# Performance work log

Hardware: AMD Instinct MI355X
Metric: run time of the kernel (lower is better)

Reference implementation:

```python
"""Hybrid autoregressive decoder block (DEPTH layers, final RMSNorm).

Per layer:
  xn = RMSNorm(h)
  p  = xn @ w_in   (one combined projection; columns split among mLSTM heads,
                    RWKV-7 heads / low-rank inputs, and the two merge gates)
  y_m = mLSTM matrix-memory branch (4 heads, causal conv on q/k, chunkwise-parallel
        exponential-gated recurrence with running-max stabiliser)
  y_r = RWKV-7 time-mix branch (16 heads, token shift, data-dependent decay,
        vector-valued delta-rule state update)
  h  = h + (sig(g_m) * y_m @ P_m + sig(g_r) * y_r @ P_r) @ w_out
  h  = h + PEER(RMSNorm(h))   (product-key retrieval of single-neuron experts)
out = RMSNorm(h)

Input x: (BATCH, SEQ, D_MODEL) float32; per-layer parameters carry a leading DEPTH axis.
Output: (BATCH, SEQ, D_MODEL).
"""
import jax, jax.numpy as jnp
from jax import lax
import numpy as np

D_MODEL = 2048
BATCH = 4
SEQ = 4096
DEPTH = 1

MLSTM_HEADS = 4
MLSTM_DK = 256
MLSTM_DV = 256
MLSTM_CONV = 4
MLSTM_CHUNK = 64
RWKV_HEADS = 16
RWKV_HEAD = 64
RWKV_WIDTH = RWKV_HEADS * RWKV_HEAD
W_LORA = 96
A_LORA = 96
G_LORA = 256
PEER_HEADS = 8
N_KEYS = 128
N_EXPERTS = N_KEYS * N_KEYS
PEER_TOPK = 16
D_KEY = 256
EXPERT_BLOCK = 128
RMS_EPS = 1e-6
GN_EPS = 64e-5
L2_EPS = 1e-12

MLSTM_QK = MLSTM_HEADS * MLSTM_DK
MLSTM_V = MLSTM_HEADS * MLSTM_DV
MLSTM_COLS = 2 * MLSTM_QK + 2 * MLSTM_V + 2 * MLSTM_HEADS
RWKV_COLS = 3 * RWKV_WIDTH + W_LORA + A_LORA + G_LORA
GATE_COLS = 2 * D_MODEL
D_IN = MLSTM_COLS + RWKV_COLS + GATE_COLS


def rms_norm(x, gain):
    xf = x.astype(jnp.float32)
    y = xf * lax.rsqrt(jnp.mean(xf * xf, axis=-1, keepdims=True) + RMS_EPS)
    return (y * gain.astype(jnp.float32)).astype(x.dtype)


def split_columns(p, sizes):
    offsets = np.cumsum(np.array(sizes))[:-1].tolist()
    return jnp.split(p, offsets, axis=-1)


def token_shift(p):
    return jnp.pad(p, ((0, 0), (1, 0), (0, 0)))[:, :-1]


def causal_depthwise_conv(p, w):
    K, C = w.shape
    return lax.conv_general_dilated(
        p, w[:, None, :].astype(p.dtype), window_strides=(1,), padding=[(K - 1, 0)],
        dimension_numbers=('NWC', 'WIO', 'NWC'), feature_group_count=C)


def mlstm_chunkwise(q, k, v, ig, lf):
    """q,k: [B,H,T,DK], v: [B,H,T,DV], ig (log input gate), lf (log forget gate): [B,H,T].
    C_t = f_t C_{t-1} + i_t k_t v_t^T, n_t = f_t n_{t-1} + i_t k_t,
    h_t = (q_t C_t) / max(|q_t . n_t|, 1), evaluated chunkwise with a max stabiliser."""
    B, H, T, DK = q.shape
    DV = v.shape[-1]
    L = MLSTM_CHUNK
    NC = T // L
    q = q * DK ** -0.5
    causal = jnp.tril(jnp.ones((L, L), dtype=bool))

    def chunks(t):
        return jnp.moveaxis(t.reshape(B, H, NC, L, *t.shape[3:]), 2, 0)

    def step(carry, xs):
        C, n, m = carry
        qc, kc, vc, igc, lfc = xs
        b = jnp.cumsum(lfc, axis=-1)
        dmat = b[..., :, None] - b[..., None, :] + igc[..., None, :]
        dmat = jnp.where(causal, dmat, -jnp.inf)
        inter = b + m[..., None]
        m_t = jnp.maximum(inter, jnp.max(dmat, axis=-1))
        s = jnp.einsum('bhtd,bhsd->bhts', qc, kc) * jnp.exp(dmat - m_t[..., None])
        w_inter = jnp.exp(inter - m_t)
        num = (jnp.einsum('bhts,bhsv->bhtv', s, vc)
               + w_inter[..., None] * jnp.einsum('bhtd,bhdv->bhtv', qc, C))
        den = jnp.sum(s, axis=-1) + w_inter * jnp.einsum('bhtd,bhd->bht', qc, n)
        h = num / jnp.maximum(jnp.abs(den), jnp.exp(-m_t))[..., None]
        g_end = b[..., -1:] - b + igc
        m_new = jnp.maximum(b[..., -1] + m, jnp.max(g_end, axis=-1))
        decay = jnp.exp(b[..., -1] + m - m_new)
        ws = jnp.exp(g_end - m_new[..., None])
        C_new = decay[..., None, None] * C + jnp.einsum('bhsd,bhsv->bhdv', kc * ws[..., None], vc)
        n_new = decay[..., None] * n + jnp.einsum('bhsd,bhs->bhd', kc, ws)
        return (C_new, n_new, m_new), h

    init = (jnp.zeros((B, H, DK, DV), jnp.float32),
            jnp.zeros((B, H, DK), jnp.float32),
            jnp.zeros((B, H), jnp.float32))
    _, h = lax.scan(step, init, tuple(chunks(t) for t in (q, k, v, ig, lf)))
    return jnp.moveaxis(h, 0, 2).reshape(B, H, T, DV)


def mlstm_branch(p, conv_w, b_i, b_f):
    B, T, _ = p.shape
    qk, v, o, i_pre, f_pre = split_columns(p, (2 * MLSTM_QK, MLSTM_V, MLSTM_V, MLSTM_HEADS, MLSTM_HEADS))
    qk = jax.nn.silu(causal_depthwise_conv(qk, conv_w))
    q, k = jnp.split(qk, 2, axis=-1)

    def heads(t):
        return t.reshape(B, T, MLSTM_HEADS, -1).transpose(0, 2, 1, 3).astype(jnp.float32)

    ig = (i_pre + b_i).astype(jnp.float32).transpose(0, 2, 1)
    lf = jax.nn.log_sigmoid((f_pre + b_f).astype(jnp.float32)).transpose(0, 2, 1)
    h = mlstm_chunkwise(heads(q), heads(k), heads(v), ig, lf)
    h = h.transpose(0, 2, 1, 3).reshape(B, T, MLSTM_V).astype(p.dtype)
    return jax.nn.sigmoid(o) * h


def wkv7_scan(r, decay, k, v, aa, bb):
    """All inputs [B,T,H,N]. S_t = S_{t-1} diag(w_t) + (S_{t-1} aa_t) bb_t^T + v_t k_t^T, y_t = S_t r_t."""
    B, T, H, N = r.shape
    xs = tuple(jnp.moveaxis(t, 1, 0) for t in (r, decay, k, v, aa, bb))

    def step(S, inp):
        r_t, w_t, k_t, v_t, a_t, b_t = inp
        sa = jnp.einsum('bhvk,bhk->bhv', S, a_t)
        S = (S * w_t[:, :, None, :] + sa[..., None] * b_t[:, :, None, :]
             + v_t[..., None] * k_t[:, :, None, :])
        return S, jnp.einsum('bhvk,bhk->bhv', S, r_t)

    _, y = lax.scan(step, jnp.zeros((B, H, N, N), jnp.float32), xs)
    return jnp.moveaxis(y, 0, 1)


def rwkv7_branch(p, mu, w0, w2, a0, a2, g2, k_k, k_a, r_k, ln_w, ln_b):
    B, T, _ = p.shape
    p = p + (token_shift(p) - p) * mu
    r, k, v, wl, al, gl = split_columns(p, (RWKV_WIDTH, RWKV_WIDTH, RWKV_WIDTH, W_LORA, A_LORA, G_LORA))
    w = -jax.nn.softplus(-(w0 + jnp.tanh(wl) @ w2).astype(jnp.float32)) - 0.5
    decay = jnp.exp(-jnp.exp(w))
    a = jax.nn.sigmoid((a0 + al @ a2).astype(jnp.float32))
    g = jax.nn.sigmoid(gl) @ g2

    def heads(t):
        return t.astype(jnp.float32).reshape(B, T, RWKV_HEADS, RWKV_HEAD)

    kk = heads(k * k_k)
    kk = kk / jnp.maximum(jnp.sqrt(jnp.sum(kk * kk, axis=-1, keepdims=True)), L2_EPS)
    k = k.astype(jnp.float32) * (1.0 + (a - 1.0) * k_a)
    rh, kh, vh = heads(r), heads(k), heads(v)
    y = wkv7_scan(rh, heads(decay), kh, vh, -kk, kk * heads(a))
    mean = jnp.mean(y, axis=-1, keepdims=True)
    var = jnp.mean(jnp.square(y - mean), axis=-1, keepdims=True)
    y = ((y - mean) * lax.rsqrt(var + GN_EPS)).reshape(B, T, RWKV_WIDTH)
    y = y * ln_w.astype(jnp.float32) + ln_b.astype(jnp.float32)
    bonus = jnp.sum(rh * kh * r_k.astype(jnp.float32), axis=-1, keepdims=True) * vh
    y = y + bonus.reshape(B, T, RWKV_WIDTH)
    return y.astype(p.dtype) * g


def peer_ffn(xn, w_query, sub_keys, expert_u, expert_v):
    """xn: [B,T,D]; sub_keys: [2,N_KEYS,D_KEY/2]; expert_u, expert_v: [N_EXPERTS,D]."""
    B, T, D = xn.shape
    NT = B * T
    xt = xn.reshape(NT, D)
    q = (xt @ w_query).reshape(NT, PEER_HEADS, 2, D_KEY // 2).astype(jnp.float32)
    s = jnp.einsum('nhpd,pkd->nhpk', q, sub_keys.astype(jnp.float32))
    v1, i1 = lax.top_k(s[:, :, 0], PEER_TOPK)
    v2, i2 = lax.top_k(s[:, :, 1], PEER_TOPK)
    cand = (v1[..., :, None] + v2[..., None, :]).reshape(NT, PEER_HEADS, PEER_TOPK * PEER_TOPK)
    best, ci = lax.top_k(cand, PEER_TOPK)
    e1 = jnp.take_along_axis(i1, ci // PEER_TOPK, axis=-1)
    e2 = jnp.take_along_axis(i2, ci % PEER_TOPK, axis=-1)
    idx = e1 * N_KEYS + e2
    gate = jax.nn.softmax(best, axis=-1)
    NB = NT // EXPERT_BLOCK
    HK = PEER_HEADS * PEER_TOPK
    xb = xt.reshape(NB, EXPERT_BLOCK, D)
    ib = idx.reshape(NB, EXPERT_BLOCK, HK)
    gb = gate.reshape(NB, EXPERT_BLOCK, HK)

    def block(args):
        xc, ic, gc = args
        act = jax.nn.gelu(jnp.einsum('cd,ced->ce', xc, expert_u[ic]), approximate=False)
        return jnp.einsum('ce,ced->cd', (gc * act).astype(xc.dtype), expert_v[ic])

    return lax.map(block, (xb, ib, gb)).reshape(B, T, D)


def setup_inputs(seed: int = 0) -> dict:
    key = jax.random.key(seed)
    ks = jax.random.split(key, 32)
    L = DEPTH

    def nrm(k, shape, scale):
        return jax.random.normal(k, shape, jnp.float32) * scale

    return {
        "x": nrm(ks[0], (BATCH, SEQ, D_MODEL), 1.0),
        "norm_mix_gain": 1.0 + nrm(ks[1], (L, D_MODEL), 0.05),
        "w_in": nrm(ks[2], (L, D_MODEL, D_IN), D_MODEL ** -0.5),
        "mlstm_conv": nrm(ks[3], (L, MLSTM_CONV, 2 * MLSTM_QK), MLSTM_CONV ** -0.5),
        "mlstm_b_i": nrm(ks[4], (L, MLSTM_HEADS), 0.1),
        "mlstm_b_f": jnp.linspace(3.0, 6.0, MLSTM_HEADS, dtype=jnp.float32)[None] + nrm(ks[5], (L, MLSTM_HEADS), 0.1),
        "rwkv_mu": jax.random.uniform(ks[6], (L, RWKV_COLS), jnp.float32),
        "rwkv_w0": nrm(ks[7], (L, RWKV_WIDTH), 0.5),
        "rwkv_w2": nrm(ks[8], (L, W_LORA, RWKV_WIDTH), W_LORA ** -0.5),
        "rwkv_a0": nrm(ks[9], (L, RWKV_WIDTH), 0.1),
        "rwkv_a2": nrm(ks[10], (L, A_LORA, RWKV_WIDTH), A_LORA ** -0.5),
        "rwkv_g2": nrm(ks[11], (L, G_LORA, RWKV_WIDTH), G_LORA ** -0.5),
        "rwkv_k_k": 0.85 + nrm(ks[12], (L, RWKV_WIDTH), 0.1),
        "rwkv_k_a": 1.0 + nrm(ks[13], (L, RWKV_WIDTH), 0.1),
        "rwkv_r_k": nrm(ks[14], (L, RWKV_HEADS, RWKV_HEAD), 0.1),
        "rwkv_ln_w": 1.0 + nrm(ks[15], (L, RWKV_WIDTH), 0.05),
        "rwkv_ln_b": nrm(ks[16], (L, RWKV_WIDTH), 0.01),
        "proj_mlstm": nrm(ks[17], (L, MLSTM_V, D_MODEL), MLSTM_V ** -0.5),
        "proj_rwkv": nrm(ks[18], (L, RWKV_WIDTH, D_MODEL), RWKV_WIDTH ** -0.5),
        "w_out": nrm(ks[19], (L, D_MODEL, D_MODEL), D_MODEL ** -0.5),
        "norm_ffn_gain": 1.0 + nrm(ks[20], (L, D_MODEL), 0.05),
        "peer_w_query": nrm(ks[21], (L, D_MODEL, PEER_HEADS * D_KEY), D_MODEL ** -0.5),
        "peer_sub_keys": nrm(ks[22], (L, 2, N_KEYS, D_KEY // 2), (D_KEY // 2) ** -0.5),
        "peer_u": nrm(ks[23], (L, N_EXPERTS, D_MODEL), D_MODEL ** -0.5),
        "peer_v": nrm(ks[24], (L, N_EXPERTS, D_MODEL), 0.5 * PEER_HEADS ** -0.5),
        "norm_final_gain": 1.0 + nrm(ks[25], (D_MODEL,), 0.05),
    }


def reference(x, norm_mix_gain, w_in, mlstm_conv, mlstm_b_i, mlstm_b_f, rwkv_mu, rwkv_w0, rwkv_w2,
              rwkv_a0, rwkv_a2, rwkv_g2, rwkv_k_k, rwkv_k_a, rwkv_r_k, rwkv_ln_w, rwkv_ln_b,
              proj_mlstm, proj_rwkv, w_out, norm_ffn_gain, peer_w_query, peer_sub_keys,
              peer_u, peer_v, norm_final_gain):
    h = x
    for l in range(DEPTH):
        xn = rms_norm(h, norm_mix_gain[l])
        p = xn @ w_in[l]
        p_m, p_r, p_g = split_columns(p, (MLSTM_COLS, RWKV_COLS, GATE_COLS))
        y_m = mlstm_branch(p_m, mlstm_conv[l], mlstm_b_i[l], mlstm_b_f[l])
        y_r = rwkv7_branch(p_r, rwkv_mu[l], rwkv_w0[l], rwkv_w2[l], rwkv_a0[l], rwkv_a2[l],
                           rwkv_g2[l], rwkv_k_k[l], rwkv_k_a[l], rwkv_r_k[l], rwkv_ln_w[l], rwkv_ln_b[l])
        g_m, g_r = jnp.split(jax.nn.sigmoid(p_g), 2, axis=-1)
        mixed = g_m * (y_m @ proj_mlstm[l]) + g_r * (y_r @ proj_rwkv[l])
        h = h + mixed @ w_out[l]
        h = h + peer_ffn(rms_norm(h, norm_ffn_gain[l]), peer_w_query[l], peer_sub_keys[l],
                         peer_u[l], peer_v[l])
    return rms_norm(h, norm_final_gain)
```

## Files before the change

kernel.hip:

```cpp
#include <hip/hip_runtime.h>
#include <hip/hip_cooperative_groups.h>
#include <cstdio>
namespace cg = cooperative_groups;

#define LAS __attribute__((address_space(3)))
typedef unsigned short bf16_t;
typedef short bf16x8 __attribute__((ext_vector_type(8)));
typedef float f32x4 __attribute__((ext_vector_type(4)));
typedef unsigned u32x4 __attribute__((ext_vector_type(4)));
typedef unsigned u32x2 __attribute__((ext_vector_type(2)));

constexpr int NT = 16384, SEQ = 4096, DM = 2048;
constexpr int LDPM = 4096, LDPR = 3584, LDPG = 4096, N1 = 11776;
constexpr size_t MiB = 1024ull * 1024ull;
constexpr size_t OFF_PM = 0, OFF_PR = 128 * MiB, OFF_PG = 240 * MiB, OFF_XN = 368 * MiB, OFF_WINT = 432 * MiB, OFF_WTS = 478 * MiB;
constexpr size_t OFF_PMT = OFF_WTS, OFF_PRT = OFF_WTS + 4 * MiB, OFF_WOT = OFF_WTS + 8 * MiB, OFF_WQT = OFF_WTS + 16 * MiB, OFF_WAT = OFF_WTS + 24 * MiB,
                 OFF_G2T = OFF_WTS + 25 * MiB, OFF_SUBK = OFF_WTS + 25 * MiB + 512 * 1024, WS_NEED = OFF_WTS + 26 * MiB;
constexpr size_t OFF_QC = OFF_XN, OFF_KC = OFF_XN + 32 * MiB, OFF_YR = OFF_WINT, OFF_Q = OFF_XN, OFF_XN2 = OFF_PR, OFF_PU = OFF_PM, OFF_PV = OFF_PM + 2048, OFF_SUBBAR = OFF_SUBK + 192 * 1024, OFF_XBAR = OFF_SUBBAR + 256,
                 OFF_SCU = OFF_SUBK + 64 * 1024, OFF_SCV = OFF_SCU + 64 * 1024;
constexpr size_t DO_WLOG = 0, DO_AG = 32 * MiB, DO_GG = 64 * MiB, DO_ALORA = 96 * MiB, DO_GB = 112 * MiB, DO_GA = DO_GB + 256 * 1024, DO_GW = DO_GA + 256 * 1024;
constexpr int LDS_BYTES = 150528;
#define XCD_BAR_WORDS 3456

struct KP {
    const float *x, *g_mix, *w_in, *conv_w, *b_i, *b_f, *mu, *w0, *w2, *a0, *a2, *g2, *k_k, *k_a, *r_k, *ln_w, *ln_b, *proj_m, *proj_r, *w_out, *g_ffn,
        *w_query, *sub_keys, *peer_u, *peer_v, *g_final;
    float* out; unsigned char* ws;
};

typedef __bf16 bf16x2_t __attribute__((ext_vector_type(2)));
typedef float f32x2_t __attribute__((ext_vector_type(2)));
__device__ __forceinline__ unsigned cvt_pk_bf16(float lo, float hi) { f32x2_t v = {lo, hi}; bf16x2_t b = __builtin_convertvector(v, bf16x2_t); return __builtin_bit_cast(unsigned, b); }
__device__ __forceinline__ bf16_t f2bf(float f) { return (bf16_t)(cvt_pk_bf16(f, 0.f) & 0xffffu); }
__device__ __forceinline__ float bf2f(bf16_t h) { return __uint_as_float((unsigned)h << 16); }
__device__ __forceinline__ float bflo(unsigned u) { return __uint_as_float(u << 16); }
__device__ __forceinline__ float bfhi(unsigned u) { return __uint_as_float(u & 0xffff0000u); }
__device__ __forceinline__ float sigm(float x) { return __builtin_amdgcn_rcpf(1.f + __expf(-x)); }
template <int CTRL> __device__ __forceinline__ float dppf(float v) { return __builtin_bit_cast(float, __builtin_amdgcn_update_dpp(0, __builtin_bit_cast(int, v), CTRL, 0xF, 0xF, true)); }
template <int CTRL> __device__ __forceinline__ unsigned dppu(unsigned v) { return (unsigned)__builtin_amdgcn_update_dpp(0, (int)v, CTRL, 0xF, 0xF, true); }
__device__ __forceinline__ float red4(float v) { v += dppf<0xB1>(v); v += dppf<0x4E>(v); return v; }
__device__ __forceinline__ float red8(float v) { v = red4(v); v += dppf<0x141>(v); return v; }
__device__ __forceinline__ float red16(float v) { v = red8(v); v += dppf<0x140>(v); return v; }
__device__ __forceinline__ float rlane(float v, int l) { return __builtin_bit_cast(float, __builtin_amdgcn_readlane(__builtin_bit_cast(int, v), l)); }
__device__ __forceinline__ float wave_sum(float v) { v = red16(v); return rlane(v, 0) + rlane(v, 16) + rlane(v, 32) + rlane(v, 48); }
__device__ __forceinline__ unsigned wave_max_u32(unsigned v) {
    v = max(v, dppu<0xB1>(v)); v = max(v, dppu<0x4E>(v)); v = max(v, dppu<0x141>(v)); v = max(v, dppu<0x140>(v));
    unsigned a = (unsigned)__builtin_amdgcn_readlane((int)v, 0), b = (unsigned)__builtin_amdgcn_readlane((int)v, 16), c = (unsigned)__builtin_amdgcn_readlane((int)v, 32), d = (unsigned)__builtin_amdgcn_readlane((int)v, 48);
    return max(max(a, b), max(c, d));
}
__device__ __forceinline__ unsigned ordf(float f) { unsigned u = __float_as_uint(f); return (u & 0x80000000u) ? ~u : (u | 0x80000000u); }
__device__ __forceinline__ float unordf(unsigned k) { return __uint_as_float((k & 0x80000000u) ? (k ^ 0x80000000u) : ~k); }

__device__ __forceinline__ int tid_l() { int t = threadIdx.x; asm volatile("" : "+v"(t)); return t; }
template <class T> __device__ __forceinline__ T* lp(T* q) { asm volatile("" : "+s"(q)); return q; }
namespace pg8 {
constexpr int BM = 256, BK = 64, HALF = 128, HTB = HALF * BK * 2, STAGE_BYTES = 8 * HTB, NXCD = 8, WGM = 8;
__device__ __forceinline__ int lds_byte(int r, int c) { const int st = (r >> 4) * 2 + (c >> 5), rr = r & 15, cc = c & 31, ob = rr * 64 + cc * 2; return st * 1024 + (ob ^ (((ob >> 9) & 1) << 5)); }
__device__ __forceinline__ void stage_rc(int b, int& R, int& C) { const int st = b / 1024, sb = b % 1024, swz = sb ^ (((sb >> 9) & 1) << 5); R = (st >> 1) * 16 + swz / 64; C = (st & 1) * 32 + (swz % 64) / 2; }
__device__ __forceinline__ int perm32(int rho) { const int n = rho >> 4, i = rho & 15; return 8 * (i >> 2) + 4 * n + (i & 3); }
struct Unit { int pm, pn; };
struct Gemm { const bf16_t* A; const bf16_t* Bt; int M, N, K, lda, ldb; };
struct StaticOrder {
    int nM, nN, nwg, G, c;
    __device__ void init(int M, int N, int G_, int c_) { nM = M / BM; nN = N / BM; nwg = nM * nN; G = G_; c = c_; }
    __device__ bool next(int i, Unit& u) const {
        const long L = (long)i * G + c; if (L >= nwg) return false;
        int wgid = (int)L; { const int q = nwg / NXCD, r = nwg % NXCD, xcd = wgid % NXCD, off = wgid / NXCD; wgid = (xcd < r ? xcd * (q + 1) : r * (q + 1) + (xcd - r) * q) + off; }
        const int nig = WGM * nN, gid = wgid / nig, fm = gid * WGM, gsz = (nM - fm) < WGM ? (nM - fm) : WGM;
        u.pm = fm + ((wgid % nig) % gsz); u.pn = (wgid % nig) / gsz; return true;
    }
};

__device__ __forceinline__ void store8(bf16_t* p, f32x4 v0, f32x4 v1) {
    u32x4 w; w.x = cvt_pk_bf16(v0[0], v0[1]); w.y = cvt_pk_bf16(v0[2], v0[3]); w.z = cvt_pk_bf16(v1[0], v1[1]); w.w = cvt_pk_bf16(v1[2], v1[3]); *(u32x4*)p = w;
}
__device__ __forceinline__ void load8(const bf16_t* p, f32x4& v0, f32x4& v1) {
    const u32x4 w = *(const u32x4*)p; v0 = (f32x4){bflo(w.x), bfhi(w.x), bflo(w.y), bfhi(w.y)}; v1 = (f32x4){bflo(w.z), bfhi(w.z), bflo(w.w), bfhi(w.w)};
}

template <int mode> struct Epi {
    static constexpr bool PERM = true;
    unsigned char* ws; unsigned char* dob; const float* x; const float* w0; const float* a0;
    __device__ __forceinline__ void operator()(const f32x4 (&acc)[2][2][4][2], const Unit& u, int wr, int wc, int fr, int fq) const {
        const int row0 = u.pm * BM + wr * 64 + fr, cb = u.pn * BM + wc * 32 + 8 * fq;
#pragma unroll
        for (int ai = 0; ai < 2; ++ai)
#pragma unroll
            for (int m = 0; m < 4; ++m) {
                const size_t row = (size_t)(row0 + ai * HALF + m * 16);
#pragma unroll
                for (int bj = 0; bj < 2; ++bj) {
                    const int col = cb + bj * HALF;
                    f32x4 v0 = acc[ai][bj][m][0], v1 = acc[ai][bj][m][1];
                    if (mode == 0) {
                        if (col < 4096) store8((bf16_t*)(ws + OFF_PM) + row * LDPM + col, v0, v1);
                        else if (col < 7680) store8((bf16_t*)(ws + OFF_PR) + row * LDPR + (col - 4096), v0, v1);
                        else {
#pragma unroll
                            for (int j = 0; j < 4; ++j) { v0[j] = sigm(v0[j]); v1[j] = sigm(v1[j]); }
                            store8((bf16_t*)(ws + OFF_PG) + row * LDPG + (col - 7680), v0, v1);
                        }
                    } else if (mode == 1) {
                        if (col < 1024) {
                            const f32x4 b0 = *(const f32x4*)(w0 + col), b1 = *(const f32x4*)(w0 + col + 4);
#pragma unroll
                            for (int j = 0; j < 4; ++j) {
                                float z = -(b0[j] + v0[j]); float sp = fmaxf(z, 0.f) + __logf(1.f + __expf(-fabsf(z))); v0[j] = -__expf(-sp - 0.5f);
                                z = -(b1[j] + v1[j]); sp = fmaxf(z, 0.f) + __logf(1.f + __expf(-fabsf(z))); v1[j] = -__expf(-sp - 0.5f);
                            }
                            store8((bf16_t*)(dob + DO_WLOG) + row * 1024 + col, v0, v1);
                        } else {
                            const int c2 = col - 1024;
                            const f32x4 b0 = *(const f32x4*)(a0 + c2), b1 = *(const f32x4*)(a0 + c2 + 4);
#pragma unroll
                            for (int j = 0; j < 4; ++j) { v0[j] = sigm(b0[j] + v0[j]); v1[j] = sigm(b1[j] + v1[j]); }
                            store8((bf16_t*)(dob + DO_AG) + row * 1024 + c2, v0, v1);
                        }
                    } else if (mode == 2) {
                        store8((bf16_t*)(dob + DO_GG) + row * 1024 + col, v0, v1);
                    } else if (mode == 3) {
                        bf16_t* pp = (bf16_t*)(ws + OFF_PG) + row * LDPG + col; f32x4 g0, g1; load8(pp, g0, g1);
                        store8(pp, g0 * v0, g1 * v1);
                    } else if (mode == 4) {
                        bf16_t* pp = (bf16_t*)(ws + OFF_PG) + row * LDPG + col; f32x4 m0, m1, g0, g1; load8(pp, m0, m1); load8(pp + 2048, g0, g1);
                        store8(pp, m0 + g0 * v0, m1 + g1 * v1);
                    } else if (mode == 5) {
                        const float* xp = x + row * DM + col; float* op = (float*)dob + row * DM + col;
                        const f32x4 x0 = *(const f32x4*)xp, x1 = *(const f32x4*)(xp + 4);
                        *(f32x4*)op = x0 + v0; *(f32x4*)(op + 4) = x1 + v1;
                    } else {
                        store8((bf16_t*)(ws + OFF_Q) + row * DM + col, v0, v1);
                    }
                    asm volatile("" ::: "memory");
                }
            }
    }
};

template <class EpiT> __device__ __forceinline__ void gemm_phase(LAS unsigned char* lds, const Gemm g, const StaticOrder& S, const EpiT& E) {
    const int tid = tid_l(), wid = __builtin_amdgcn_readfirstlane(tid >> 6), lane = tid & 63, wr = wid >> 2, wc = wid & 3, fr = lane & 15, fq = lane >> 4;
    const int K = g.K, nt = K / BK;
    unsigned voffA[2], voffB[2];
#pragma unroll
    for (int i = 0; i < 2; ++i) { int R, C; stage_rc(tid * 16 + i * 8192, R, C); const int Rb = (R & ~31) + perm32(R & 31);
        voffA[i] = (unsigned)(R * g.lda + C) * 2u; voffB[i] = (unsigned)(Rb * g.ldb + C) * 2u; }
    const size_t kstep = (size_t)(BK * 2);
    const size_t hstepA = (size_t)HALF * g.lda * 2, hstepB = (size_t)HALF * g.ldb * 2;
    const size_t tstepA = 2 * hstepA, tstepB = 2 * hstepB;
    const unsigned ldsw = (unsigned)wid * 1024u;
    const int aoff = lds_byte(wr * 64 + fr, fq * 8), boff = lds_byte(wc * 32 + fr, fq * 8);
#define PG8_SA(b, h) (((b) * 2 + (h)) * HTB)
#define PG8_SB(b, h) ((4 + (b) * 2 + (h)) * HTB)
#define PG8_STAGE(bufoff, gbase, voff) do { _Pragma("unroll") for (int _i = 0; _i < 2; ++_i) \
        __builtin_amdgcn_global_load_lds((const unsigned*)((const char*)(gbase) + (voff)[_i]), (LAS unsigned*)(lds + (bufoff) + ldsw + _i * 8192), 16, 0, 0); } while (0)
#define PG8_LDA(dst, b, h) do { _Pragma("unroll") for (int m = 0; m < 4; ++m) _Pragma("unroll") for (int k = 0; k < 2; ++k) dst[m][k] = *(const LAS bf16x8*)(lds + PG8_SA(b, h) + aoff + m * 2048 + k * 1024); } while (0)
#define PG8_LDB(dst, b, h) do { _Pragma("unroll") for (int n = 0; n < 2; ++n) _Pragma("unroll") for (int k = 0; k < 2; ++k) dst[n][k] = *(const LAS bf16x8*)(lds + PG8_SB(b, h) + boff + n * 2048 + k * 1024); } while (0)
#define PG8_MMA(ai, bj, At, Bt) do { __builtin_amdgcn_s_setprio(1); _Pragma("unroll") for (int m = 0; m < 4; ++m) _Pragma("unroll") for (int n = 0; n < 2; ++n) _Pragma("unroll") for (int k = 0; k < 2; ++k) \
        acc[ai][bj][m][n] = __builtin_amdgcn_mfma_f32_16x16x32_bf16(Bt[n][k], At[m][k], acc[ai][bj][m][n], 0, 0, 0); __builtin_amdgcn_s_setprio(0); } while (0)
#define PG8_WAIT_V(n) asm volatile("s_waitcnt vmcnt(" #n ")" ::: "memory")
#define PG8_WAIT_L(n) asm volatile("s_waitcnt lgkmcnt(" #n ")" ::: "memory")
#define PG8_BAR __builtin_amdgcn_s_barrier()
#define PG8_SCHED __builtin_amdgcn_sched_barrier(0)
    Unit cur, nxt; int ui = 0;
    if (!S.next(0, cur)) return;
    f32x4 acc[2][2][4][2];
#pragma unroll
    for (int a = 0; a < 2; ++a)
#pragma unroll
        for (int b = 0; b < 2; ++b)
#pragma unroll
            for (int m = 0; m < 4; ++m)
#pragma unroll
                for (int n = 0; n < 2; ++n) acc[a][b][m][n] = (f32x4){0.f, 0.f, 0.f, 0.f};
    bf16x8 At[4][2], B0[2][2], B1[2][2];
    const char* cA = (const char*)g.A + (size_t)cur.pm * tstepA; const char* cB = (const char*)g.Bt + (size_t)cur.pn * tstepB;
    PG8_STAGE(PG8_SB(0, 0), cB, voffB); PG8_STAGE(PG8_SA(0, 0), cA, voffA); PG8_STAGE(PG8_SB(0, 1), cB + hstepB, voffB); PG8_STAGE(PG8_SA(0, 1), cA + hstepA, voffA);
    if (wr == 1) PG8_BAR;
    PG8_WAIT_V(4); PG8_BAR;
    PG8_STAGE(PG8_SB(1, 0), cB + kstep, voffB); PG8_STAGE(PG8_SA(1, 0), cA + kstep, voffA); PG8_STAGE(PG8_SB(1, 1), cB + hstepB + kstep, voffB);
    PG8_WAIT_V(6); PG8_BAR;
    for (;;) {
        const bool has_next = S.next(ui + 1, nxt);
        const char* nA = has_next ? (const char*)g.A + (size_t)nxt.pm * tstepA : cA; const char* nB = has_next ? (const char*)g.Bt + (size_t)nxt.pn * tstepB : cB;
        for (int t = 0; t < nt; t += 2) {
            const bool last = (t == nt - 2);
            const char* a1 = cA + (size_t)(t + 1) * kstep;
            const char* a2 = last ? nA : cA + (size_t)(t + 2) * kstep; const char* b2 = last ? nB : cB + (size_t)(t + 2) * kstep;
            const char* a3 = a2 + kstep; const char* b3 = b2 + kstep;
            PG8_LDB(B0, 0, 0); PG8_SCHED; PG8_LDA(At, 0, 0); PG8_STAGE(PG8_SA(1, 1), a1 + hstepA, voffA);
            PG8_WAIT_L(8); PG8_BAR; PG8_WAIT_L(0); PG8_MMA(0, 0, At, B0); PG8_BAR; PG8_SCHED;
            PG8_LDB(B1, 0, 1); PG8_STAGE(PG8_SB(0, 0), b2, voffB);
            PG8_BAR; PG8_WAIT_L(0); PG8_MMA(0, 1, At, B1); PG8_BAR;
            PG8_LDA(At, 0, 1); PG8_STAGE(PG8_SA(0, 0), a2, voffA);
            PG8_BAR; PG8_WAIT_L(0); PG8_MMA(1, 0, At, B0); PG8_BAR; PG8_SCHED;
            PG8_STAGE(PG8_SB(0, 1), b2 + hstepB, voffB);
            PG8_WAIT_V(6); PG8_BAR; PG8_MMA(1, 1, At, B1); PG8_BAR;
            PG8_LDB(B0, 1, 0); PG8_SCHED; PG8_LDA(At, 1, 0); PG8_STAGE(PG8_SA(0, 1), a2 + hstepA, voffA);
            PG8_WAIT_L(8); PG8_BAR; PG8_WAIT_L(0); PG8_MMA(0, 0, At, B0); PG8_BAR; PG8_SCHED;
            PG8_LDB(B1, 1, 1); PG8_STAGE(PG8_SB(1, 0), b3, voffB);
            PG8_BAR; PG8_WAIT_L(0); PG8_MMA(0, 1, At, B1); PG8_BAR;
            PG8_LDA(At, 1, 1); PG8_STAGE(PG8_SA(1, 0), a3, voffA);
            PG8_BAR; PG8_WAIT_L(0); PG8_MMA(1, 0, At, B0); PG8_BAR; PG8_SCHED;
            PG8_STAGE(PG8_SB(1, 1), b3 + hstepB, voffB);
            PG8_WAIT_V(6); PG8_BAR; PG8_MMA(1, 1, At, B1); PG8_BAR;
        }
        E(acc, cur, wr, wc, fr, fq);
        if (!has_next) break;
#pragma unroll
        for (int a = 0; a < 2; ++a)
#pragma unroll
            for (int b = 0; b < 2; ++b)
#pragma unroll
                for (int m = 0; m < 4; ++m)
#pragma unroll
                    for (int n = 0; n < 2; ++n) acc[a][b][m][n] = (f32x4){0.f, 0.f, 0.f, 0.f};
        cur = nxt; cA = nA; cB = nB; ++ui;
    }
    PG8_WAIT_V(0);
    if (wr == 0) PG8_BAR;
    PG8_BAR;
#undef PG8_SA
#undef PG8_SB
#undef PG8_STAGE
#undef PG8_LDA
#undef PG8_LDB
#undef PG8_MMA
#undef PG8_WAIT_V
#undef PG8_WAIT_L
#undef PG8_BAR
#undef PG8_SCHED
}
}

__device__ __forceinline__ void rmsnorm_rows(const float* src, const float* gain, bf16_t* dst, int gw, int nw, int lane) {
    for (int row = gw; row < NT; row += nw) {
        const f32x4* s = (const f32x4*)(src + (size_t)row * DM);
        f32x4 v[8]; float ss = 0.f;
#pragma unroll
        for (int i = 0; i < 8; ++i) { v[i] = s[i * 64 + lane]; ss += v[i][0] * v[i][0] + v[i][1] * v[i][1] + v[i][2] * v[i][2] + v[i][3] * v[i][3]; }
        ss = wave_sum(ss);
        const float r = rsqrtf(ss * (1.f / DM) + 1e-6f);
        u32x2* d = (u32x2*)(dst + (size_t)row * DM);
#pragma unroll
        for (int i = 0; i < 8; ++i) { const f32x4 gg = ((const f32x4*)gain)[i * 64 + lane]; u32x2 o; o.x = cvt_pk_bf16(v[i][0] * r * gg[0], v[i][1] * r * gg[1]); o.y = cvt_pk_bf16(v[i][2] * r * gg[2], v[i][3] * r * gg[3]); d[i * 64 + lane] = o; }
    }
}

__device__ __forceinline__ void tr_tile(const float* src, int ld, int c0, int nvalid, int k0, bf16_t* dst, int ldd, int r0, int kd0, LAS float* tile, int lane) {
    f32x4 v[16];
    const int c4 = (lane & 15) * 4, kb = lane >> 4;
#pragma unroll
    for (int i = 0; i < 16; ++i) { v[i] = (f32x4){0.f, 0.f, 0.f, 0.f}; if (c4 < nvalid) v[i] = *(const f32x4*)(src + (size_t)(k0 + kb + 4 * i) * ld + c0 + c4); }
#pragma unroll
    for (int i = 0; i < 16; ++i) { const int k = kb + 4 * i; tile[k * 65 + c4] = v[i][0]; tile[k * 65 + c4 + 1] = v[i][1]; tile[k * 65 + c4 + 2] = v[i][2]; tile[k * 65 + c4 + 3] = v[i][3]; }
#pragma unroll
    for (int i = 0; i < 8; ++i) {
        const int c = (lane >> 3) + 8 * i, k8 = (lane & 7) * 8;
        float f[8];
#pragma unroll
        for (int j = 0; j < 8; ++j) f[j] = tile[(k8 + j) * 65 + c];
        u32x4 w; w.x = cvt_pk_bf16(f[0], f[1]); w.y = cvt_pk_bf16(f[2], f[3]); w.z = cvt_pk_bf16(f[4], f[5]); w.w = cvt_pk_bf16(f[6], f[7]);
        *(u32x4*)(dst + (size_t)(r0 + c) * ldd + kd0 + k8) = w;
    }
}

__device__ void phase_prep(const KP& p, LAS unsigned char* lds) {
    const int tid = tid_l(), lane = tid & 63, G = gridDim.x, bid = blockIdx.x;
    unsigned char* ws = p.ws;
    rmsnorm_rows(p.x, p.g_mix, (bf16_t*)(ws + OFF_XN), bid * 8 + (tid >> 6), G * 8, lane);
    LAS float* tile = (LAS float*)lds + (tid >> 6) * (64 * 65 + 16);
    for (int j = bid * 8 + (tid >> 6); j < 8960; j += G * 8) {
        const float* src; bf16_t* dst; int ld = 2048, ldd, c0, nv = 64, rt, kt;
        if (j < 5888) { rt = j >> 5; kt = j & 31; src = p.w_in; ld = 11720; dst = (bf16_t*)(ws + OFF_WINT); ldd = 2048;
            if (rt < 64) c0 = 64 * rt; else if (rt < 119) c0 = 4104 + 64 * (rt - 64); else if (rt == 119) { c0 = 4096; nv = 8; } else c0 = 7624 + 64 * (rt - 120); }
        else if (j < 6400) { const int q = j - 5888; rt = q >> 4; kt = q & 15; src = p.proj_m; dst = (bf16_t*)(ws + OFF_PMT); ldd = 1024; c0 = rt * 64; }
        else if (j < 6912) { const int q = j - 6400; rt = q >> 4; kt = q & 15; src = p.proj_r; dst = (bf16_t*)(ws + OFF_PRT); ldd = 1024; c0 = rt * 64; }
        else if (j < 7936) { const int q = j - 6912; rt = q >> 5; kt = q & 31; src = p.w_out; dst = (bf16_t*)(ws + OFF_WOT); ldd = 2048; c0 = rt * 64; }
        else { const int q = j - 7936; rt = q >> 5; kt = q & 31; src = p.w_query; dst = (bf16_t*)(ws + OFF_WQT); ldd = 2048; c0 = rt * 64; }
        tr_tile(src, ld, c0, nv, kt * 64, dst, ldd, rt * 64, kt * 64, tile, lane);
    }
    const int gt = bid * 512 + tid, gn = G * 512;
    bf16_t* WAT = (bf16_t*)(ws + OFF_WAT);
    for (int i = gt; i < 2048 * 256; i += gn) { const int r = i >> 8, k = i & 255; float v = 0.f;
        if (r < 1024) { if (k < 96) v = p.w2[k * 1024 + r]; } else { if (k >= 96 && k < 192) v = p.a2[(k - 96) * 1024 + (r - 1024)]; }
        WAT[i] = f2bf(v); }
    bf16_t* G2T = (bf16_t*)(ws + OFF_G2T);
    for (int i = gt; i < 1024 * 256; i += gn) { const int r = i >> 8, k = i & 255; G2T[i] = f2bf(p.g2[k * 1024 + r]); }
    bf16_t* SK = (bf16_t*)(ws + OFF_SUBK);
    for (int i = gt; i < 2 * 128 * 128; i += gn) SK[i] = f2bf(p.sub_keys[i]);
    if (gt == 0) *(unsigned*)(ws + OFF_SUBBAR) = 0u;
    for (int i = gt; i < XCD_BAR_WORDS; i += gn) ((unsigned*)(ws + OFF_XBAR))[i] = 0u;
}

__device__ __forceinline__ float bfel(const u32x4& w, int e) { const unsigned u = w[e >> 1]; return (e & 1) ? bfhi(u) : bflo(u); }
__device__ void phase_lora_prep(const KP& p) {
    const bf16_t* PR = (const bf16_t*)(p.ws + OFF_PR);
    bf16_t* AL = (bf16_t*)((unsigned char*)p.out + DO_ALORA);
    const int gt = blockIdx.x * 512 + threadIdx.x, gn = gridDim.x * 512;
    for (int i = gt; i < NT * 64; i += gn) {
        const int tok = i >> 6, g = i & 63;
        u32x4 o = (u32x4){0u, 0u, 0u, 0u};
        if (g < 24 || g >= 32) {
            const int sc = (g < 24) ? (3072 + 8 * g) : (3264 + 8 * (g - 32));
            const u32x4 cu = *(const u32x4*)(PR + (size_t)tok * LDPR + sc);
            u32x4 pv = (u32x4){0u, 0u, 0u, 0u};
            if ((tok & (SEQ - 1)) != 0) pv = *(const u32x4*)(PR + (size_t)(tok - 1) * LDPR + sc);
            const f32x4 m0 = *(const f32x4*)(p.mu + sc), m1 = *(const f32x4*)(p.mu + sc + 4);
            float f[8];
#pragma unroll
            for (int q = 0; q < 4; ++q) {
                const float c0 = bflo(cu[q]), c1 = bfhi(cu[q]), p0 = bflo(pv[q]), p1 = bfhi(pv[q]);
                const float mm0 = (q < 2) ? m0[2 * q] : m1[2 * q - 4], mm1 = (q < 2) ? m0[2 * q + 1] : m1[2 * q - 3];
                f[2 * q] = c0 + (p0 - c0) * mm0; f[2 * q + 1] = c1 + (p1 - c1) * mm1;
            }
            if (g < 12) {
#pragma unroll
                for (int q = 0; q < 8; ++q) f[q] = tanhf(f[q]);
            } else if (g >= 32) {
#pragma unroll
                for (int q = 0; q < 8; ++q) f[q] = sigm(f[q]);
            }
            o.x = cvt_pk_bf16(f[0], f[1]); o.y = cvt_pk_bf16(f[2], f[3]); o.z = cvt_pk_bf16(f[4], f[5]); o.w = cvt_pk_bf16(f[6], f[7]);
        }
        *(u32x4*)(AL + (size_t)tok * 512 + 8 * g) = o;
    }
    {
        const bf16_t* PM = (const bf16_t*)(p.ws + OFF_PM);
        bf16_t* QC = (bf16_t*)(p.ws + OFF_QC); bf16_t* KC = (bf16_t*)(p.ws + OFF_KC);
        for (int i = gt; i < (NT / 8) * 256; i += gn) {
            const int tb = i >> 8, col = (i & 255) * 8; const int tok0 = tb * 8, t0 = tok0 & (SEQ - 1);
            f32x4 cw[4][2];
#pragma unroll
            for (int j = 0; j < 4; ++j) { cw[j][0] = *(const f32x4*)(p.conv_w + j * 2048 + col); cw[j][1] = *(const f32x4*)(p.conv_w + j * 2048 + col + 4); }
            u32x4 raw[11];
#pragma unroll
            for (int q = 0; q < 11; ++q) { const bool neg = (t0 - 3 + q) < 0; u32x4 v = *(const u32x4*)(PM + (size_t)(tok0 + (neg ? 0 : q - 3)) * LDPM + col); if (neg) v = (u32x4){0u, 0u, 0u, 0u}; raw[q] = v; }
            const float scl = (col < 1024) ? 0.0625f : 1.f;
            bf16_t* dst = (col < 1024) ? (QC + (size_t)tok0 * 1024 + col) : (KC + (size_t)tok0 * 1024 + (col - 1024));
#pragma unroll
            for (int r = 0; r < 8; ++r) {
                float o[8];
#pragma unroll
                for (int e = 0; e < 8; ++e) {
                    const float c0 = (e < 4) ? cw[0][0][e] : cw[0][1][e - 4], c1 = (e < 4) ? cw[1][0][e] : cw[1][1][e - 4], c2 = (e < 4) ? cw[2][0][e] : cw[2][1][e - 4], c3 = (e < 4) ? cw[3][0][e] : cw[3][1][e - 4];
                    float sv = c0 * bfel(raw[r], e) + c1 * bfel(raw[r + 1], e) + c2 * bfel(raw[r + 2], e) + c3 * bfel(raw[r + 3], e);
                    o[e] = sv * sigm(sv) * scl;
                }
                u32x4 pk; pk.x = cvt_pk_bf16(o[0], o[1]); pk.y = cvt_pk_bf16(o[2], o[3]); pk.z = cvt_pk_bf16(o[4], o[5]); pk.w = cvt_pk_bf16(o[6], o[7]);
                *(u32x4*)(dst + (size_t)r * 1024) = pk;
            }
        }
    }
    {
        const int lane = threadIdx.x & 63, gw = blockIdx.x * 8 + (threadIdx.x >> 6), nw = gridDim.x * 8;
        float* GB = (float*)((unsigned char*)p.out + DO_GB); float* GA = (float*)((unsigned char*)p.out + DO_GA); float* GW = (float*)((unsigned char*)p.out + DO_GW);
        for (int task = gw; task < 1024; task += nw) {
            const int bh = task >> 6, c = task & 63, bb = bh >> 2, h = bh & 3; const size_t tok = (size_t)bb * SEQ + c * 64 + lane;
            const float iv = bf2f(PR[tok * LDPR + 3520 + h]) + p.b_i[h], fv = bf2f(PR[tok * LDPR + 3524 + h]) + p.b_f[h];
            float lf = fminf(fv, 0.f) - __logf(1.f + __expf(-fabsf(fv)));
#pragma unroll
            for (int d = 1; d < 64; d <<= 1) { const float y = __shfl_up(lf, d); if (lane >= d) lf += y; }
            const float bl = rlane(lf, 63);
            const int o = bh * SEQ + c * 64 + lane;
            GB[o] = lf; GA[o] = iv - lf; GW[o] = __expf(bl - lf + iv);
        }
    }
}

constexpr size_t OFF_YRAW = OFF_WINT, OFF_BON = OFF_WINT + 32 * MiB;
struct RwOps { f32x4 a0, q0, w0, b0, k0; float v, v2, br, kr; };
__device__ __forceinline__ f32x2_t lo2(f32x4 v) { return __builtin_shufflevector(v, v, 0, 1); }
__device__ __forceinline__ f32x2_t hi2(f32x4 v) { return __builtin_shufflevector(v, v, 2, 3); }
__device__ __forceinline__ f32x2_t fma2(f32x2_t a, f32x2_t b, f32x2_t c) { return __builtin_elementwise_fma(a, b, c); }
__device__ void rwkv_scan(const KP& p, int blk, LAS unsigned char* lds) {
    const int tid0 = tid_l();
    const int bh = blk >> 1, half = blk & 1, b = bh >> 4, h = bh & 15;
    constexpr int BUFB = 53760;
    const bf16_t* PR = (const bf16_t*)(p.ws + OFF_PR);
    const bf16_t* WLOG = (const bf16_t*)((const unsigned char*)p.out + DO_WLOG);
    const bf16_t* AG = (const bf16_t*)((const unsigned char*)p.out + DO_AG);
    bf16_t* YRAW = (bf16_t*)(p.ws + OFF_YRAW); float* BON = (float*)(p.ws + OFF_BON);
    const size_t tokbase = (size_t)b * SEQ;
    if (tid0 < 256) {
        const int wv = tid0 >> 6, pi = (tid0 >> 4) & 3, j4 = (tid0 & 15) * 4;
        const int rlA = 8 * wv + pi, rlB = rlA + 4, rowA = 32 * half + rlA, rowB = 32 * half + rlB;
        f32x2_t A0 = (f32x2_t){0.f, 0.f}, A1 = A0, B0 = A0, B1 = A0;
        __syncthreads();
        for (int c = 0; c < 128; ++c) {
            const LAS float* bp = (const LAS float*)(lds + (c & 1) * BUFB);
            LAS float* yb = (LAS float*)(lds + (c & 1) * BUFB + 49408);
#define RW_LD(O, s) do { const LAS float* q_ = bp + (s) * 64 + j4; O.a0 = *(const LAS f32x4*)(q_); O.b0 = *(const LAS f32x4*)(q_ + 2048); O.w0 = *(const LAS f32x4*)(q_ + 4096); O.k0 = *(const LAS f32x4*)(q_ + 6144); \
            O.q0 = *(const LAS f32x4*)(q_ + 8192); O.v = bp[10240 + (s) * 64 + rowA]; O.v2 = bp[10240 + (s) * 64 + rowB]; O.br = bp[12288 + (s)]; O.kr = bp[12320 + (s)]; } while (0)
#define RW_STEP(O, s) do { \
            f32x2_t paA = A0 * lo2(O.a0), pyA = A0 * lo2(O.q0), paB = B0 * lo2(O.a0), pyB = B0 * lo2(O.q0); \
            paA = fma2(A1, hi2(O.a0), paA); pyA = fma2(A1, hi2(O.q0), pyA); paB = fma2(B1, hi2(O.a0), paB); pyB = fma2(B1, hi2(O.q0), pyB); \
            float saA = paA.x + paA.y, yyA = pyA.x + pyA.y, saB = paB.x + paB.y, yyB = pyB.x + pyB.y; \
            saA += dppf<0xB1>(saA); saB += dppf<0xB1>(saB); yyA += dppf<0xB1>(yyA); yyB += dppf<0xB1>(yyB); \
            saA += dppf<0x4E>(saA); saB += dppf<0x4E>(saB); yyA += dppf<0x4E>(yyA); yyB += dppf<0x4E>(yyB); \
            saA += dppf<0x141>(saA); saB += dppf<0x141>(saB); yyA += dppf<0x141>(yyA); yyB += dppf<0x141>(yyB); \
            saA += dppf<0x140>(saA); saB += dppf<0x140>(saB); yyA += dppf<0x140>(yyA); yyB += dppf<0x140>(yyB); \
            const f32x2_t sA2 = (f32x2_t){saA, saA}, vA2 = (f32x2_t){O.v, O.v}, sB2 = (f32x2_t){saB, saB}, vB2 = (f32x2_t){O.v2, O.v2}; \
            A0 = fma2(A0, lo2(O.w0), fma2(vA2, lo2(O.k0), sA2 * lo2(O.b0))); A1 = fma2(A1, hi2(O.w0), fma2(vA2, hi2(O.k0), sA2 * hi2(O.b0))); \
            B0 = fma2(B0, lo2(O.w0), fma2(vB2, lo2(O.k0), sB2 * lo2(O.b0))); B1 = fma2(B1, hi2(O.w0), fma2(vB2, hi2(O.k0), sB2 * hi2(O.b0))); \
            if ((tid0 & 15) == 0) { yb[(s) * 32 + rlA] = yyA + saA * O.br + O.v * O.kr; yb[(s) * 32 + rlB] = yyB + saB * O.br + O.v2 * O.kr; } } while (0)
            RwOps o0, o1;
            RW_LD(o0, 0);
#pragma unroll 1
            for (int s = 0; s < 32; s += 2) {
                RW_LD(o1, s + 1);
                RW_STEP(o0, s);
                { const int sn = (s + 2 < 32) ? s + 2 : 31; RW_LD(o0, sn); }
                RW_STEP(o1, s + 1);
            }
#undef RW_LD
#undef RW_STEP
            __syncthreads();
        }
    } else {
        const int ht = tid0 - 256, tt = ht >> 3, cg8 = (ht & 7) * 8, ch = h * 64 + cg8;
        float mur[8], muk[8], muv[8], kkc[8], kac[8], rkc[8];
#pragma unroll
        for (int e = 0; e < 8; ++e) { mur[e] = p.mu[ch + e]; muk[e] = p.mu[1024 + ch + e]; muv[e] = p.mu[2048 + ch + e]; kkc[e] = p.k_k[ch + e]; kac[e] = p.k_a[ch + e]; rkc[e] = p.r_k[ch + e]; }
        for (int c = -1; c < 128; ++c) {
            if (c >= 1) {
                const LAS float* yb = (const LAS float*)(lds + ((c - 1) & 1) * BUFB + 49408);
                const int r4 = (ht & 7) * 4; const f32x4 y4 = *(const LAS f32x4*)(yb + tt * 32 + r4);
                u32x2 ov; ov.x = cvt_pk_bf16(y4[0], y4[1]); ov.y = cvt_pk_bf16(y4[2], y4[3]);
                *(u32x2*)(YRAW + (tokbase + (size_t)(c - 1) * 32 + tt) * 1024 + h * 64 + 32 * half + r4) = ov;
            }
            if (c + 1 < 128) {
                const int cn = c + 1, t = cn * 32 + tt; const size_t tok = tokbase + t;
                LAS float* bp = (LAS float*)(lds + (cn & 1) * BUFB);
                const bf16_t* pr_ = PR + tok * LDPR + ch;
                const u32x4 r4 = *(const u32x4*)pr_, k4 = *(const u32x4*)(pr_ + 1024), v4 = *(const u32x4*)(pr_ + 2048);
                u32x4 pr4 = (u32x4){0u, 0u, 0u, 0u}, pk4 = pr4, pv4 = pr4;
                if (t > 0) { pr4 = *(const u32x4*)(pr_ - LDPR); pk4 = *(const u32x4*)(pr_ - LDPR + 1024); pv4 = *(const u32x4*)(pr_ - LDPR + 2048); }
                const u32x4 w4 = *(const u32x4*)(WLOG + tok * 1024 + ch), a4 = *(const u32x4*)(AG + tok * 1024 + ch);
                float r[8], k[8], v[8], kk[8], av[8], dec[8];
                float n2 = 0.f;
#pragma unroll
                for (int e = 0; e < 8; ++e) {
                    const float rc = bfel(r4, e), kc = bfel(k4, e), vc = bfel(v4, e);
                    r[e] = rc + (bfel(pr4, e) - rc) * mur[e]; k[e] = kc + (bfel(pk4, e) - kc) * muk[e]; v[e] = vc + (bfel(pv4, e) - vc) * muv[e];
                    kk[e] = k[e] * kkc[e]; n2 += kk[e] * kk[e]; av[e] = bfel(a4, e); dec[e] = __expf(bfel(w4, e));
                }
                n2 = red8(n2);
                const float inv = 1.f / fmaxf(sqrtf(n2), 1e-12f);
                float br = 0.f, kr = 0.f, bon = 0.f;
                f32x4 oa[2], ob[2], ow[2], ok[2], oq[2], ovv[2];
#pragma unroll
                for (int e = 0; e < 8; ++e) {
                    const float kn = kk[e] * inv, k3 = k[e] * (1.f + (av[e] - 1.f) * kac[e]), bb = kn * av[e];
                    oa[e >> 2][e & 3] = -kn; ob[e >> 2][e & 3] = bb; ow[e >> 2][e & 3] = dec[e]; ok[e >> 2][e & 3] = k3; oq[e >> 2][e & 3] = dec[e] * r[e]; ovv[e >> 2][e & 3] = v[e];
                    br += bb * r[e]; kr += k3 * r[e]; bon += r[e] * k3 * rkc[e];
                }
                br = red8(br); kr = red8(kr); bon = red8(bon);
                LAS float* q_ = bp + tt * 64 + cg8;
#pragma unroll
                for (int i = 0; i < 2; ++i) { *(LAS f32x4*)(q_ + 4 * i) = oa[i]; *(LAS f32x4*)(q_ + 2048 + 4 * i) = ob[i]; *(LAS f32x4*)(q_ + 4096 + 4 * i) = ow[i]; *(LAS f32x4*)(q_ + 6144 + 4 * i) = ok[i];
                    *(LAS f32x4*)(q_ + 8192 + 4 * i) = oq[i]; *(LAS f32x4*)(q_ + 10240 + 4 * i) = ovv[i]; }
                if ((ht & 7) == 0) { bp[12288 + tt] = br; bp[12320 + tt] = kr; if (half == 0) BON[tok * 16 + h] = bon; }
            }
            __syncthreads();
        }
        {
            const LAS float* yb = (const LAS float*)(lds + (127 & 1) * BUFB + 49408);
            const int r4 = (ht & 7) * 4; const f32x4 y4 = *(const LAS f32x4*)(yb + tt * 32 + r4);
            u32x2 ov; ov.x = cvt_pk_bf16(y4[0], y4[1]); ov.y = cvt_pk_bf16(y4[2], y4[3]);
            *(u32x2*)(YRAW + (tokbase + (size_t)127 * 32 + tt) * 1024 + h * 64 + 32 * half + r4) = ov;
        }
    }
}

__device__ void phase_rwkv_post(const KP& p) {
    const bf16_t* PR = (const bf16_t*)(p.ws + OFF_PR);
    const bf16_t* GG = (const bf16_t*)((const unsigned char*)p.out + DO_GG);
    bf16_t* YR = (bf16_t*)(p.ws + OFF_YRAW); const float* BON = (const float*)(p.ws + OFF_BON);
    const int gt = blockIdx.x * 512 + tid_l(), gn = gridDim.x * 512;
    for (int i = gt; i < NT * 256; i += gn) {
        const int tok = i >> 8, h = (i >> 4) & 15, ch = h * 64 + (i & 15) * 4;
        const u32x2 y2 = *(const u32x2*)(YR + (size_t)tok * 1024 + ch), v2 = *(const u32x2*)(PR + (size_t)tok * LDPR + 2048 + ch), g2 = *(const u32x2*)(GG + (size_t)tok * 1024 + ch);
        u32x2 pv2 = (u32x2){0u, 0u};
        if ((tok & (SEQ - 1)) != 0) pv2 = *(const u32x2*)(PR + (size_t)(tok - 1) * LDPR + 2048 + ch);
        const float bon = BON[tok * 16 + h];
        const f32x4 muv = *(const f32x4*)(p.mu + 2048 + ch), lnw = *(const f32x4*)(p.ln_w + ch), lnb = *(const f32x4*)(p.ln_b + ch);
        const f32x4 y = (f32x4){bflo(y2.x), bfhi(y2.x), bflo(y2.y), bfhi(y2.y)}, vc = (f32x4){bflo(v2.x), bfhi(v2.x), bflo(v2.y), bfhi(v2.y)}, vp = (f32x4){bflo(pv2.x), bfhi(pv2.x), bflo(pv2.y), bfhi(pv2.y)};
        const f32x4 g = (f32x4){bflo(g2.x), bfhi(g2.x), bflo(g2.y), bfhi(g2.y)};
        const f32x4 v = vc + (vp - vc) * muv;
        const float mean = red16(y[0] + y[1] + y[2] + y[3]) * (1.f / 64.f);
        const f32x4 d = y - mean;
        const float var = red16(d[0] * d[0] + d[1] * d[1] + d[2] * d[2] + d[3] * d[3]) * (1.f / 64.f);
        const float rs = rsqrtf(var + 64e-5f);
        const f32x4 res = (d * rs * lnw + lnb + bon * v) * g;
        u32x2 ov; ov.x = cvt_pk_bf16(res[0], res[1]); ov.y = cvt_pk_bf16(res[2], res[3]);
        *(u32x2*)(YR + (size_t)tok * 1024 + ch) = ov;
    }
}

typedef short v4i16_t __attribute__((ext_vector_type(4)));
__device__ __forceinline__ bf16x8 tr_frag(const LAS unsigned char* base, int stride_b, int krow0, int ncol0, int lane) {
    const int g = lane >> 4, q = (lane & 15) >> 2, pp = lane & 3;
    const LAS unsigned char* a0 = base + (krow0 + 8 * g + q) * stride_b + (ncol0 + 4 * pp) * 2;
    const v4i16_t x = __builtin_amdgcn_ds_read_tr16_b64_v4i16((LAS v4i16_t*)a0), y = __builtin_amdgcn_ds_read_tr16_b64_v4i16((LAS v4i16_t*)(a0 + 4 * stride_b));
    return (bf16x8){x[0], x[1], x[2], x[3], y[0], y[1], y[2], y[3]};
}
__device__ void mlstm_run(const KP& p, int item, LAS unsigned char* lds) {
    const int tid0 = tid_l();
    const int bh = item >> 3, b = bh >> 2, h = bh & 3, dv0 = (item & 7) * 32;
    const size_t tokbase = (size_t)b * SEQ;
    LAS bf16_t* Qs = (LAS bf16_t*)(lds + 0);
    LAS bf16_t* Ks = (LAS bf16_t*)(lds + 33792);
    LAS bf16_t* Vs = (LAS bf16_t*)(lds + 67584);
    LAS bf16_t* Vws = (LAS bf16_t*)(lds + 74752);
    LAS bf16_t* Ss = (LAS bf16_t*)(lds + 81920);
    LAS bf16_t* CT0 = (LAS bf16_t*)(lds + 91136);
    LAS bf16_t* Os = (LAS bf16_t*)(lds + 141824);
    LAS float* BC = (LAS float*)(lds + 146944);
    LAS float* GAs = (LAS float*)(lds + 147200);
    const bf16_t* QC = (const bf16_t*)(p.ws + OFF_QC); const bf16_t* KC = (const bf16_t*)(p.ws + OFF_KC);
    bf16_t* PM = (bf16_t*)(p.ws + OFF_PM);
    const float* GB = (const float*)((const unsigned char*)p.out + DO_GB); const float* GA = (const float*)((const unsigned char*)p.out + DO_GA); const float* GW = (const float*)((const unsigned char*)p.out + DO_GW);
    for (int i = tid0; i < 2 * 48 * 264 / 2; i += 512) ((LAS unsigned*)CT0)[i] = 0u;
    for (int i = tid0; i < 2 * 64 * 56 / 2; i += 512) ((LAS unsigned*)Vs)[i] = 0u;
    __syncthreads();
    if (tid0 < 64) Vs[tid0 * 56 + 32] = (bf16_t)0x3F80;
    f32x4 cacc[6];
#pragma unroll
    for (int i = 0; i < 6; ++i) cacc[i] = (f32x4){0.f, 0.f, 0.f, 0.f};
    u32x4 q4[4], k4[4], vo4; float gb = 0.f, ga = 0.f, gwv = 0.f;
#define ML_LOAD(c, TID) do { const int row_ = (TID) >> 3, pc_ = (TID) & 7; const size_t tk_ = tokbase + (size_t)(c) * 64; \
        const bf16_t* qp_ = QC + (tk_ + row_) * 1024 + h * 256 + pc_ * 32; const bf16_t* kp_ = KC + (tk_ + row_) * 1024 + h * 256 + pc_ * 32; \
        _Pragma("unroll") for (int i_ = 0; i_ < 4; ++i_) { q4[i_] = *(const u32x4*)(qp_ + 8 * i_); k4[i_] = *(const u32x4*)(kp_ + 8 * i_); } \
        const int sg_ = (TID) & 255, s_ = sg_ >> 2, g_ = sg_ & 3; \
        vo4 = *(const u32x4*)(PM + (tk_ + s_) * LDPM + ((TID) < 256 ? 2048 : 3072) + h * 256 + dv0 + 8 * g_); \
        gwv = GW[bh * SEQ + (c) * 64 + s_]; \
        if ((TID) < 64) { gb = GB[bh * SEQ + (c) * 64 + (TID)]; ga = GA[bh * SEQ + (c) * 64 + (TID)]; } } while (0)
    ML_LOAD(0, tid0);
    __syncthreads();
    int cur = 0;
    for (int c = 0; c < 64; ++c) {
        int tid = tid0; asm volatile("" : "+v"(tid));
        const int lane = tid & 63, w = tid >> 6, fr = lane & 15, fq = lane >> 4;
        LAS bf16_t* CTc = CT0 + cur * (48 * 264); LAS bf16_t* CTn = CT0 + (cur ^ 1) * (48 * 264);
        {
            const int row = tid >> 3, pc = tid & 7;
#pragma unroll
            for (int i = 0; i < 4; ++i) { *(LAS u32x4*)(Qs + row * 264 + pc * 32 + 8 * i) = q4[i]; *(LAS u32x4*)(Ks + row * 264 + pc * 32 + 8 * i) = k4[i]; }
            const int sg = tid & 255, s = sg >> 2, g = sg & 3;
            if (tid < 256) {
                *(LAS u32x4*)(Vs + s * 56 + 8 * g) = vo4;
                u32x4 wv;
#pragma unroll
                for (int e = 0; e < 4; ++e) wv[e] = cvt_pk_bf16(bflo(vo4[e]) * gwv, bfhi(vo4[e]) * gwv);
                *(LAS u32x4*)(Vws + s * 56 + 8 * g) = wv;
                if (g == 0) Vws[s * 56 + 32] = f2bf(gwv);
            } else {
                if (c > 0) { const u32x4 yv = *(const LAS u32x4*)(Os + s * 40 + 8 * g); *(u32x4*)(PM + (tokbase + (size_t)(c - 1) * 64 + s) * LDPM + 3072 + h * 256 + dv0 + 8 * g) = yv; }
                *(LAS u32x4*)(Os + s * 40 + 8 * g) = vo4;
            }
            if (tid < 64) { BC[tid] = gb; GAs[tid] = ga; }
        }
        asm volatile("" ::: "memory");
        if (c + 1 < 64) ML_LOAD(c + 1, tid);
        asm volatile("" ::: "memory");
        __syncthreads();
        {
            const int mt = w >> 1, ntb = (w & 1) * 2;
            f32x4 s0 = (f32x4){0.f, 0.f, 0.f, 0.f}, s1 = s0;
#pragma unroll
            for (int ks = 0; ks < 8; ++ks) {
                const bf16x8 a = *(const LAS bf16x8*)(Qs + (16 * mt + fr) * 264 + 32 * ks + 8 * fq);
                const bf16x8 b0 = *(const LAS bf16x8*)(Ks + (16 * ntb + fr) * 264 + 32 * ks + 8 * fq);
                const bf16x8 b1 = *(const LAS bf16x8*)(Ks + (16 * (ntb + 1) + fr) * 264 + 32 * ks + 8 * fq);
                s0 = __builtin_amdgcn_mfma_f32_16x16x32_bf16(a, b0, s0, 0, 0, 0);
                s1 = __builtin_amdgcn_mfma_f32_16x16x32_bf16(a, b1, s1, 0, 0, 0);
            }
            const int sA = 16 * ntb + fr, sB = sA + 16;
            const float gA = GAs[sA], gB = GAs[sB];
#pragma unroll
            for (int j = 0; j < 4; ++j) {
                const int t = 16 * mt + 4 * fq + j; const float bt = BC[t];
                const float vA = (sA <= t) ? s0[j] * __expf(bt + gA) : 0.f, vB = (sB <= t) ? s1[j] * __expf(bt + gB) : 0.f;
                Ss[t * 72 + sA] = f2bf(vA); Ss[t * 72 + sB] = f2bf(vB);
            }
        }
        __syncthreads();
        {
            const int mt = w >> 1, nt = w & 1;
            f32x4 aA = (f32x4){0.f, 0.f, 0.f, 0.f}, aB = aA, xA = aA, xB = aA;
#pragma unroll
            for (int ks = 0; ks < 2; ++ks) {
                const bf16x8 a = *(const LAS bf16x8*)(Ss + (16 * mt + fr) * 72 + 32 * ks + 8 * fq);
                const bf16x8 bm = tr_frag((const LAS unsigned char*)Vs, 112, 32 * ks, 16 * nt, lane);
                const bf16x8 bx = tr_frag((const LAS unsigned char*)Vs, 112, 32 * ks, 32, lane);
                aA = __builtin_amdgcn_mfma_f32_16x16x32_bf16(a, bm, aA, 0, 0, 0);
                xA = __builtin_amdgcn_mfma_f32_16x16x32_bf16(a, bx, xA, 0, 0, 0);
            }
#pragma unroll
            for (int ks = 0; ks < 8; ++ks) {
                const bf16x8 a = *(const LAS bf16x8*)(Qs + (16 * mt + fr) * 264 + 32 * ks + 8 * fq);
                const bf16x8 bm = *(const LAS bf16x8*)(CTc + (16 * nt + fr) * 264 + 32 * ks + 8 * fq);
                const bf16x8 bx = *(const LAS bf16x8*)(CTc + (32 + fr) * 264 + 32 * ks + 8 * fq);
                aB = __builtin_amdgcn_mfma_f32_16x16x32_bf16(a, bm, aB, 0, 0, 0);
                xB = __builtin_amdgcn_mfma_f32_16x16x32_bf16(a, bx, xB, 0, 0, 0);
            }
#pragma unroll
            for (int j = 0; j < 4; ++j) {
                const int t = 16 * mt + 4 * fq + j; const float eb = __expf(BC[t]);
                const float num = aA[j] + eb * aB[j];
                const float den = __shfl(xA[j] + eb * xB[j], lane & 48);
                const float hv = num / fmaxf(fabsf(den), 1.f);
                LAS bf16_t* op = Os + t * 40 + 16 * nt + fr;
                *op = f2bf(hv * sigm(bf2f(*op)));
            }
            const float decay = __expf(BC[63]);
            bf16x8 bw[3][2];
#pragma unroll
            for (int n3 = 0; n3 < 3; ++n3)
#pragma unroll
                for (int ks = 0; ks < 2; ++ks) bw[n3][ks] = tr_frag((const LAS unsigned char*)Vws, 112, 32 * ks, 16 * n3, lane);
#pragma unroll
            for (int m2 = 0; m2 < 2; ++m2) {
                const int mtk = 2 * w + m2;
                const bf16x8 ka0 = tr_frag((const LAS unsigned char*)Ks, 528, 0, 16 * mtk, lane), ka1 = tr_frag((const LAS unsigned char*)Ks, 528, 32, 16 * mtk, lane);
#pragma unroll
                for (int n3 = 0; n3 < 3; ++n3) {
                    f32x4 cc = cacc[m2 * 3 + n3] * decay;
                    cc = __builtin_amdgcn_mfma_f32_16x16x32_bf16(ka0, bw[n3][0], cc, 0, 0, 0);
                    cc = __builtin_amdgcn_mfma_f32_16x16x32_bf16(ka1, bw[n3][1], cc, 0, 0, 0);
                    cacc[m2 * 3 + n3] = cc;
                    u32x2 pk; pk.x = cvt_pk_bf16(cc[0], cc[1]); pk.y = cvt_pk_bf16(cc[2], cc[3]);
                    *(LAS u32x2*)(CTn + (16 * n3 + fr) * 264 + 16 * mtk + 4 * fq) = pk;
                }
            }
        }
        cur ^= 1;
        __syncthreads();
    }
    if (tid0 >= 256) { const int sg = tid0 & 255, s = sg >> 2, g = sg & 3; const u32x4 yv = *(const LAS u32x4*)(Os + s * 40 + 8 * g);
        *(u32x4*)(PM + (tokbase + (size_t)63 * 64 + s) * LDPM + 3072 + h * 256 + dv0 + 8 * g) = yv; }
#undef ML_LOAD
}

__device__ void phase_norm2(const KP& p) {
    const int tid = tid_l(), lane = tid & 63, G = gridDim.x, bid = blockIdx.x;
    rmsnorm_rows(p.out, p.g_ffn, (bf16_t*)(p.ws + OFF_XN2), bid * 8 + (tid >> 6), G * 8, lane);
}
typedef float v16f_t __attribute__((ext_vector_type(16)));
typedef float v32f_t __attribute__((ext_vector_type(32)));
typedef unsigned v6u_t __attribute__((ext_vector_type(6)));
__device__ void convert_tables(const KP& p, int gw, int nw) {
    const int lane = tid_l() & 63;
    for (int tb = 0; tb < 2; ++tb) {
        const float* src = tb ? p.peer_v : p.peer_u; unsigned char* dst = p.ws + (tb ? OFF_PV : OFF_PU); float* sc = (float*)(p.ws + (tb ? OFF_SCV : OFF_SCU));
        for (int row = gw; row < 16384; row += nw) {
            const float* sp = src + (size_t)row * DM + lane * 32;
            f32x4 v[8]; float am = 0.f;
#pragma unroll
            for (int q = 0; q < 8; ++q) { v[q] = *(const f32x4*)(sp + q * 4);
                am = fmaxf(am, fmaxf(fmaxf(fabsf(v[q][0]), fabsf(v[q][1])), fmaxf(fabsf(v[q][2]), fabsf(v[q][3])))); }
            const unsigned amu = wave_max_u32(__float_as_uint(am));
            const float amax = __uint_as_float(amu);
            float scl = 1.f;
            if (amax > 0.f) scl = exp2f(floorf(log2f(7.5f / amax)));
            if (lane == 0) sc[row] = 1.f / scl;
            v16f_t xa, xb;
#pragma unroll
            for (int q = 0; q < 4; ++q)
#pragma unroll
                for (int j = 0; j < 4; ++j) { xa[q * 4 + j] = v[q][j] * scl; xb[q * 4 + j] = v[4 + q][j] * scl; }
            const v6u_t pk = __builtin_amdgcn_cvt_scalef32_2xpk16_fp6_f32(xa, xb, 1.0f);
            unsigned char* dp = dst + (size_t)row * 8192 + lane * 8;
#pragma unroll
            for (int k = 0; k < 3; ++k) { u32x2 o; o.x = pk[2 * k]; o.y = pk[2 * k + 1]; *(u32x2*)(dp + k * 512) = o; }
        }
    }
}

__device__ void phase_peer(const KP& p, LAS unsigned char* lds) {
    const int tid = tid_l(), lane = tid & 63, w = tid >> 6, fr = lane & 15, fq = lane >> 4;
    LAS unsigned* KEYS = (LAS unsigned*)lds;
    LAS int* TI = (LAS int*)(lds + 32768);
    LAS float* TG = (LAS float*)(lds + 49152);
    const bf16_t* Q = (const bf16_t*)(p.ws + OFF_Q);
    const bf16_t* SK = (const bf16_t*)(p.ws + OFF_SUBK);
    const bf16_t* XN2 = (const bf16_t*)(p.ws + OFF_XN2);
    const unsigned char* PU = p.ws + OFF_PU; const unsigned char* PV = p.ws + OFF_PV;
    const float* SCU = (const float*)(p.ws + OFF_SCU); const float* SCV = (const float*)(p.ws + OFF_SCV);
    float* out = p.out;
    LAS int* IJ = (LAS int*)(lds + 65536);
    int ci[4], cj[4]; bool cv[4];
#pragma unroll
    for (int m = 0; m < 4; ++m) { const int e = m * 16 + fr; int i = 0, base = 0;
        for (; i < 16; ++i) { const int cnt = 16 / (i + 1); if (e < base + cnt) break; base += cnt; }
        cv[m] = i < 16; ci[m] = cv[m] ? i : 0; cj[m] = cv[m] ? e - base : 0;
        if (w == 0 && fq == 0) IJ[e] = cv[m] ? ci[m] * 16 + cj[m] : 0; }
    const int pp_ = w >> 2, ntb = (w & 3) * 2;
    __syncthreads();
    LAS float* xs = (LAS float*)(lds + 66048) + w * 2048;
    LAS int* PERM = (LAS int*)(lds + 65792);
    {
        v16f_t ta, tb;
#pragma unroll
        for (int i = 0; i < 16; ++i) { ta[i] = 0.125f * i; tb[i] = (i < 8) ? 2.f + 0.25f * i : 4.f + 0.5f * (i - 8); }
        const v6u_t pk = __builtin_amdgcn_cvt_scalef32_2xpk16_fp6_f32(ta, tb, 1.0f);
        const v32f_t un = __builtin_amdgcn_cvt_scalef32_pk32_f32_fp6(pk, 1.0f);
#pragma unroll
        for (int m = 0; m < 32; ++m) { const float val = un[m]; const float c = val < 2.f ? val * 8.f : (val < 4.f ? 16.f + (val - 2.f) * 4.f : 24.f + (val - 4.f) * 2.f);
            if (tid == 0) PERM[m] = ((int)(c + 0.5f) & 31); }
    }
    __syncthreads();
    for (int tile = blockIdx.x; tile < NT / 32; tile += gridDim.x) {
        const int tk0 = tile * 32;
        bf16x8 bfr[2][4];
#pragma unroll
        for (int n = 0; n < 2; ++n)
#pragma unroll
            for (int ks = 0; ks < 4; ++ks) bfr[n][ks] = *(const bf16x8*)(SK + (size_t)(pp_ * 128 + 16 * (ntb + n) + fr) * 128 + 32 * ks + 8 * fq);
        bf16x8 afn[2][4];
#pragma unroll
        for (int mt = 0; mt < 2; ++mt)
#pragma unroll
            for (int ks = 0; ks < 4; ++ks) afn[mt][ks] = *(const bf16x8*)(Q + (size_t)(tk0 + 16 * mt + fr) * DM + pp_ * 128 + 32 * ks + 8 * fq);
        for (int h = 0; h < 8; ++h) {
            {
                bf16x8 af[2][4];
#pragma unroll
                for (int mt = 0; mt < 2; ++mt)
#pragma unroll
                    for (int ks = 0; ks < 4; ++ks) af[mt][ks] = afn[mt][ks];
                if (h + 1 < 8) {
#pragma unroll
                    for (int mt = 0; mt < 2; ++mt)
#pragma unroll
                        for (int ks = 0; ks < 4; ++ks) afn[mt][ks] = *(const bf16x8*)(Q + (size_t)(tk0 + 16 * mt + fr) * DM + (h + 1) * 256 + pp_ * 128 + 32 * ks + 8 * fq);
                }
                f32x4 acc[2][2];
#pragma unroll
                for (int a_ = 0; a_ < 2; ++a_)
#pragma unroll
                    for (int b_ = 0; b_ < 2; ++b_) acc[a_][b_] = (f32x4){0.f, 0.f, 0.f, 0.f};
#pragma unroll
                for (int ks = 0; ks < 4; ++ks)
#pragma unroll
                    for (int mt = 0; mt < 2; ++mt)
#pragma unroll
                        for (int n = 0; n < 2; ++n) acc[mt][n] = __builtin_amdgcn_mfma_f32_16x16x32_bf16(af[mt][ks], bfr[n][ks], acc[mt][n], 0, 0, 0);
#pragma unroll
                for (int mt = 0; mt < 2; ++mt)
#pragma unroll
                    for (int n = 0; n < 2; ++n)
#pragma unroll
                        for (int j = 0; j < 4; ++j) { const int tokl = 16 * mt + 4 * fq + j, key = 16 * (ntb + n) + fr;
                            KEYS[(tokl * 2 + pp_) * 128 + key] = (ordf(acc[mt][n][j]) & ~0x7Fu) | (unsigned)key; }
            }
            __syncthreads();
            {
                const int tokl = 4 * w + fq, rb = lane & 48;
                unsigned top[2];
#pragma unroll
                for (int pp = 0; pp < 2; ++pp) {
                    unsigned kx[8];
#pragma unroll
                    for (int m = 0; m < 8; ++m) kx[m] = KEYS[(tokl * 2 + pp) * 128 + fr + 16 * m];
                    unsigned tp = 0u;
                    for (int it = 0; it < 16; ++it) {
                        unsigned M = max(max(max(kx[0], kx[1]), max(kx[2], kx[3])), max(max(kx[4], kx[5]), max(kx[6], kx[7])));
                        M = max(M, dppu<0xB1>(M)); M = max(M, dppu<0x4E>(M)); M = max(M, dppu<0x141>(M)); M = max(M, dppu<0x140>(M));
                        if (fr == it) tp = M;
#pragma unroll
                        for (int m = 0; m < 8; ++m) kx[m] = (kx[m] == M) ? 0u : kx[m];
                    }
                    top[pp] = tp;
                }
                unsigned cnd[4];
#pragma unroll
                for (int m = 0; m < 4; ++m) {
                    const float v1 = unordf((unsigned)__shfl((int)top[0], rb + ci[m]) & ~0x7Fu), v2 = unordf((unsigned)__shfl((int)top[1], rb + cj[m]) & ~0x7Fu);
                    cnd[m] = cv[m] ? ((ordf(v1 + v2) & ~0x3Fu) | (unsigned)(m * 16 + fr)) : 0u;
                }
                unsigned best = 0u;
                for (int it = 0; it < 16; ++it) {
                    unsigned M = max(max(cnd[0], cnd[1]), max(cnd[2], cnd[3]));
                    M = max(M, dppu<0xB1>(M)); M = max(M, dppu<0x4E>(M)); M = max(M, dppu<0x141>(M)); M = max(M, dppu<0x140>(M));
                    if (fr == it) best = M;
#pragma unroll
                    for (int m = 0; m < 4; ++m) cnd[m] = (cnd[m] == M) ? 0u : cnd[m];
                }
                const int ij = IJ[best & 0x3Fu];
                const float bv = unordf(best & ~0x3Fu);
                const int e1 = __shfl((int)top[0], rb + (ij >> 4)) & 0x7F, e2 = __shfl((int)top[1], rb + (ij & 15)) & 0x7F;
                const float mx = __shfl(bv, rb);
                const float ev = __expf(bv - mx);
                const float sum = red16(ev);
                TI[tokl * 128 + h * 16 + fr] = e1 * 128 + e2; TG[tokl * 128 + h * 16 + fr] = ev / sum;
            }
            __syncthreads();
        }
        for (int q = 0; q < 4; ++q) {
            const int tokl = 4 * w + q; const size_t tok = (size_t)tk0 + tokl;
#pragma unroll
            for (int i = 0; i < 4; ++i) { const u32x4 x4 = *(const u32x4*)(XN2 + tok * DM + i * 512 + lane * 8);
                *(LAS f32x4*)(xs + i * 512 + lane * 8) = (f32x4){bflo(x4[0]), bfhi(x4[0]), bflo(x4[1]), bfhi(x4[1])}; *(LAS f32x4*)(xs + i * 512 + lane * 8 + 4) = (f32x4){bflo(x4[2]), bfhi(x4[2]), bflo(x4[3]), bfhi(x4[3])}; }
            float xv[32], acc[32];
#pragma unroll
            for (int m = 0; m < 32; ++m) { xv[m] = xs[32 * lane + PERM[m]]; acc[m] = 0.f; }
#define PE_ISSUE(E, e_) do { const int ee_ = (e_) < 128 ? (e_) : 127; const int idx_ = __builtin_amdgcn_readfirstlane(TI[tokl * 128 + ee_]); \
                E.gate = __builtin_bit_cast(float, __builtin_amdgcn_readfirstlane(__builtin_bit_cast(int, TG[tokl * 128 + ee_]))); \
                const unsigned char* up_ = PU + (size_t)idx_ * 8192 + lane * 8; \
                E.u0 = *(const u32x2*)up_; E.u1 = *(const u32x2*)(up_ + 512); E.u2 = *(const u32x2*)(up_ + 1024); \
                E.v0 = *(const u32x2*)(up_ + 2048); E.v1 = *(const u32x2*)(up_ + 2560); E.v2 = *(const u32x2*)(up_ + 3072); \
                E.su = SCU[idx_]; E.sv = SCV[idx_]; } while (0)
#define PE_COMPUTE(E) do { \
                const v32f_t uf = __builtin_amdgcn_cvt_scalef32_pk32_f32_fp6((v6u_t){E.u0.x, E.u0.y, E.u1.x, E.u1.y, E.u2.x, E.u2.y}, 1.0f); \
                float d0 = 0.f, d1 = 0.f, d2 = 0.f, d3 = 0.f; \
                _Pragma("unroll") for (int m = 0; m < 8; ++m) { d0 += xv[4 * m] * uf[4 * m]; d1 += xv[4 * m + 1] * uf[4 * m + 1]; d2 += xv[4 * m + 2] * uf[4 * m + 2]; d3 += xv[4 * m + 3] * uf[4 * m + 3]; } \
                const float act = wave_sum((d0 + d1) + (d2 + d3)) * E.su; \
                const float coef = E.gate * 0.5f * act * (1.f + erff(act * 0.70710678118f)) * E.sv; \
                const v32f_t vf = __builtin_amdgcn_cvt_scalef32_pk32_f32_fp6((v6u_t){E.v0.x, E.v0.y, E.v1.x, E.v1.y, E.v2.x, E.v2.y}, 1.0f); \
                _Pragma("unroll") for (int m = 0; m < 32; ++m) acc[m] += coef * vf[m]; } while (0)
            {
                struct PeEx { u32x2 u0, u1, u2, v0, v1, v2; float su, sv, gate; };
                PeEx q0, q1;
                PE_ISSUE(q0, 0); PE_ISSUE(q1, 1);
#pragma unroll 1
                for (int e = 0; e < 128; e += 2) {
                    PE_COMPUTE(q0); PE_ISSUE(q0, e + 2);
                    PE_COMPUTE(q1); PE_ISSUE(q1, e + 3);
                }
            }
#undef PE_ISSUE
#undef PE_COMPUTE
#pragma unroll
            for (int m = 0; m < 32; ++m) xs[32 * lane + PERM[m]] = acc[m];
            float ss = 0.f;
            float* orow = out + tok * DM;
            f32x4 hv[8];
#pragma unroll
            for (int i = 0; i < 8; ++i) { const f32x4 pa = *(const LAS f32x4*)(xs + i * 256 + lane * 4); const f32x4 h0 = *(const f32x4*)(orow + i * 256 + lane * 4);
                hv[i] = pa + h0; ss += hv[i][0] * hv[i][0] + hv[i][1] * hv[i][1] + hv[i][2] * hv[i][2] + hv[i][3] * hv[i][3]; }
            ss = wave_sum(ss);
            const float r = rsqrtf(ss * (1.f / DM) + 1e-6f);
#pragma unroll
            for (int i = 0; i < 8; ++i) { const f32x4 g0 = *(const f32x4*)(p.g_final + i * 256 + lane * 4); *(f32x4*)(orow + i * 256 + lane * 4) = hv[i] * r * g0; }
        }
        __syncthreads();
    }
}

#define XB_TMO      128
#define XB_XCNT(j)  (256  + 64 * (j))
#define XB_XSUB(j)  (1280 + 64 * (j))
#define XB_XGEN(j)  (2304 + 64 * (j))
#define XB_TOP      3328
#define XB_TOPGEN   3392
#define XB_SPIN_CAP (1u << 18)
__device__ __forceinline__ unsigned xb_ld(unsigned* p)              { return __hip_atomic_load(p, __ATOMIC_RELAXED, __HIP_MEMORY_SCOPE_AGENT); }
__device__ __forceinline__ unsigned xb_add(unsigned* p, unsigned v) { return __hip_atomic_fetch_add(p, v, __ATOMIC_RELAXED, __HIP_MEMORY_SCOPE_AGENT); }
__device__ __forceinline__ unsigned xb_xcc_id() { return (unsigned)__builtin_amdgcn_s_getreg((3 << 11) | 20) & 0xFu; }
#define XB_SPIN(cond, bar) do { unsigned _sp = 0; while (cond) { __builtin_amdgcn_s_sleep(1); \
    if ((++_sp & 255u) == 0u) { if (xb_ld(&(bar)[XB_TMO])) break; if (_sp > XB_SPIN_CAP) { atomicAdd(&(bar)[XB_TMO], 1u); break; } } } } while (0)
struct XcdBarrier { unsigned* bar; unsigned x; volatile LAS unsigned* st; };
__device__ __forceinline__ XcdBarrier xcd_barrier_post(unsigned* bar, volatile LAS unsigned* st) {
    XcdBarrier b; b.bar = bar; b.x = xb_xcc_id(); b.st = st;
    if (threadIdx.x == 0) (void)xb_add(&bar[XB_XCNT(b.x)], 1u);
    return b;
}
__device__ __forceinline__ void xcd_barrier_complete(unsigned* bar, unsigned x, unsigned& nloc, unsigned& nx) {
    const unsigned G = gridDim.x * gridDim.y * gridDim.z;
    unsigned sum, cnt, mine, sp = 0u;
    for (;;) {
        sum = 0u; cnt = 0u; mine = 0u;
#pragma unroll
        for (unsigned j = 0; j < 16; ++j) { const unsigned c = xb_ld(&bar[XB_XCNT(j)]); sum += c; cnt += (c > 0u) ? 1u : 0u; mine = (j == x) ? c : mine; }
        if (sum == G) break;
        __builtin_amdgcn_s_sleep(1);
        if ((++sp & 255u) == 0u) { if (xb_ld(&bar[XB_TMO])) break; if (sp > XB_SPIN_CAP) { atomicAdd(&bar[XB_TMO], 1u); break; } }
    }
    nloc = mine > 0u ? mine : 1u; nx = cnt > 0u ? cnt : 1u;
}
__device__ __forceinline__ void xcd_barrier(const XcdBarrier& b) {
    asm volatile("s_waitcnt vmcnt(0)" ::: "memory");
    __syncthreads();
    if (threadIdx.x == 0) {
        unsigned* bar = b.bar;
        __builtin_amdgcn_s_waitcnt(0);
        unsigned nloc = b.st[0], nx = b.st[1];
        if (nloc == 0u) { xcd_barrier_complete(bar, b.x, nloc, nx); b.st[0] = nloc; b.st[1] = nx; }
        const unsigned old = xb_add(&bar[XB_XSUB(b.x)], 1u);
        const unsigned gen = old / nloc;
        if (old + 1u == (gen + 1u) * nloc) {
            __builtin_amdgcn_fence(__ATOMIC_RELEASE, "agent");
            asm volatile("s_waitcnt vmcnt(0)" ::: "memory");
            const unsigned og = xb_add(&bar[XB_TOP], 1u);
            const unsigned tg = og / nx;
            if (og + 1u == (tg + 1u) * nx) xb_add(&bar[XB_TOPGEN], 1u);
            else XB_SPIN(xb_ld(&bar[XB_TOPGEN]) == tg, bar);
            __builtin_amdgcn_fence(__ATOMIC_ACQUIRE, "agent");
            xb_add(&bar[XB_XGEN(b.x)], 1u);
            asm volatile("s_waitcnt vmcnt(0)" ::: "memory");
        } else {
            XB_SPIN(xb_ld(&bar[XB_XGEN(b.x)]) == gen, bar);
            __builtin_amdgcn_fence(__ATOMIC_ACQUIRE, "agent");
            asm volatile("s_waitcnt vmcnt(0)" ::: "memory");
        }
    }
    __syncthreads();
}

__global__ void __launch_bounds__(512) fwd_megakernel(KP p) {
    extern __shared__ __attribute__((aligned(16))) unsigned char smem[];
    LAS unsigned char* lds = (LAS unsigned char*)smem;
    cg::grid_group grid = cg::this_grid();
#define GRID_SYNC() do { asm volatile("s_waitcnt vmcnt(0) lgkmcnt(0)" ::: "memory"); __syncthreads(); grid.sync(); asm volatile("" ::: "memory"); } while (0)
    const int G = gridDim.x, bid = blockIdx.x;
    unsigned char* ws = p.ws; unsigned char* dob = (unsigned char*)p.out;

#define RUN_GEMM(MODE, ...) do { unsigned char* ws = lp(p.ws); unsigned char* dob = lp((unsigned char*)p.out); const pg8::Gemm g_ = pg8::Gemm{__VA_ARGS__}; pg8::StaticOrder S_; S_.init(g_.M, g_.N, G, bid); \
        const pg8::Epi<MODE> E_{ws, dob, p.x, p.w0, p.a0}; pg8::gemm_phase(lds, g_, S_, E_); } while (0)
    volatile LAS unsigned* xst = (volatile LAS unsigned*)(lds + 150512);
    if (threadIdx.x < 4) xst[threadIdx.x] = 0u;
    phase_prep(p, lds);
    GRID_SYNC();
    const XcdBarrier xbar = xcd_barrier_post((unsigned*)(p.ws + OFF_XBAR), xst);
#define XSYNC() do { xcd_barrier(xbar); asm volatile("" ::: "memory"); } while (0)
    RUN_GEMM(0, (const bf16_t*)(ws + OFF_XN), (const bf16_t*)(ws + OFF_WINT), NT, N1, 2048, 2048, 2048);
    XSYNC();
    phase_lora_prep(p);
    XSYNC();
    RUN_GEMM(1, (const bf16_t*)(dob + DO_ALORA), (const bf16_t*)(ws + OFF_WAT), NT, 2048, 256, 512, 256);
    RUN_GEMM(2, (const bf16_t*)(dob + DO_ALORA) + 256, (const bf16_t*)(ws + OFF_G2T), NT, 1024, 256, 512, 256);
    XSYNC();
    if (bid < 128) rwkv_scan(p, bid, lds);
    else {
        mlstm_run(p, bid - 128, lds);
        convert_tables(p, (bid - 128) * 8 + (tid_l() >> 6), 1024);
        __builtin_amdgcn_fence(__ATOMIC_RELEASE, "agent"); __syncthreads();
        if (threadIdx.x == 0) { unsigned* cnt = (unsigned*)(p.ws + OFF_SUBBAR); __hip_atomic_fetch_add(cnt, 1u, __ATOMIC_RELAXED, __HIP_MEMORY_SCOPE_AGENT);
            while (__hip_atomic_load(cnt, __ATOMIC_RELAXED, __HIP_MEMORY_SCOPE_AGENT) < 128u) __builtin_amdgcn_s_sleep(2); }
        __syncthreads(); __builtin_amdgcn_fence(__ATOMIC_ACQUIRE, "agent");
        { unsigned char* ws = lp(p.ws); unsigned char* dob = lp((unsigned char*)p.out); const pg8::Gemm g_ = pg8::Gemm{(const bf16_t*)(ws + OFF_PM) + 3072, (const bf16_t*)(ws + OFF_PMT), NT, 2048, 1024, LDPM, 1024};
          pg8::StaticOrder S_; S_.init(g_.M, g_.N, 128, bid - 128); const pg8::Epi<3> E_{ws, dob, p.x, p.w0, p.a0}; pg8::gemm_phase(lds, g_, S_, E_); }
    }
    XSYNC();
    phase_rwkv_post(p);
    XSYNC();
    RUN_GEMM(4, (const bf16_t*)(ws + OFF_YR), (const bf16_t*)(ws + OFF_PRT), NT, 2048, 1024, 1024, 1024);
    XSYNC();
    RUN_GEMM(5, (const bf16_t*)(ws + OFF_PG), (const bf16_t*)(ws + OFF_WOT), NT, 2048, 2048, LDPG, 2048);
    XSYNC();
    phase_norm2(p);
    XSYNC();
    RUN_GEMM(6, (const bf16_t*)(ws + OFF_XN2), (const bf16_t*)(ws + OFF_WQT), NT, 2048, 2048, 2048, 2048);
    XSYNC();
    phase_peer(p, lds);
}

extern "C" void kernel_launch(void* const* d_in, const int* in_sizes, int n_in, void* d_out, int out_size, void* d_ws, size_t ws_size, hipStream_t stream) {
    static int grid_blocks = 0;
    if (grid_blocks == 0) {
        if (n_in != 26 || out_size != NT * DM || ws_size < WS_NEED) { fprintf(stderr, "kernel_launch: unexpected shapes: n_in %d out %d ws %zu (need %zu)\n", n_in, out_size, ws_size, (size_t)WS_NEED); grid_blocks = -1; return; }
        int dev = 0, cus = 0, per_cu = 0;
        hipGetDevice(&dev);
        hipDeviceGetAttribute(&cus, hipDeviceAttributeMultiprocessorCount, dev);
        if (hipFuncSetAttribute((const void*)fwd_megakernel, hipFuncAttributeMaxDynamicSharedMemorySize, LDS_BYTES) != hipSuccess) { fprintf(stderr, "kernel_launch: hipFuncSetAttribute failed\n"); grid_blocks = -1; return; }
        hipOccupancyMaxActiveBlocksPerMultiprocessor(&per_cu, (const void*)fwd_megakernel, 512, LDS_BYTES);
        if (per_cu < 1) { fprintf(stderr, "kernel_launch: occupancy query says %d blocks per CU\n", per_cu); per_cu = 1; }
        (void)hipGetLastError();
        grid_blocks = cus * 1;
    }
    if (grid_blocks < 0) return;
    KP p{};
    const float** pp = (const float**)&p;
    for (int i = 0; i < 26; ++i) pp[i] = (const float*)d_in[i];
    p.out = (float*)d_out; p.ws = (unsigned char*)d_ws;
    void* args[] = {&p};
    hipError_t e = hipLaunchCooperativeKernel((void*)fwd_megakernel, dim3(grid_blocks), dim3(512), args, LDS_BYTES, stream);
    if (e != hipSuccess) fprintf(stderr, "cooperative launch failed: %s (grid %d)\n", hipGetErrorString(e), grid_blocks);
}
```

Before: 3.179 ms.

## Fuse FFN norm into GEMM epilogue, overlap transposes, pipeline RWKV scan loads

```diff
diff --git a/kernel.hip b/kernel.hip
--- a/kernel.hip
+++ b/kernel.hip
@@ -53,6 +53,7 @@
 
 __device__ __forceinline__ int tid_l() { int t = threadIdx.x; asm volatile("" : "+v"(t)); return t; }
 template <class T> __device__ __forceinline__ T* lp(T* q) { asm volatile("" : "+s"(q)); return q; }
+__device__ __forceinline__ int bid_l() { int b = blockIdx.x; asm volatile("" : "+s"(b)); return b; }
 namespace pg8 {
 constexpr int BM = 256, BK = 64, HALF = 128, HTB = HALF * BK * 2, STAGE_BYTES = 8 * HTB, NXCD = 8, WGM = 8;
 __device__ __forceinline__ int lds_byte(int r, int c) { const int st = (r >> 4) * 2 + (c >> 5), rr = r & 15, cc = c & 31, ob = rr * 64 + cc * 2; return st * 1024 + (ob ^ (((ob >> 9) & 1) << 5)); }
@@ -80,7 +81,7 @@
 
 template <int mode> struct Epi {
     static constexpr bool PERM = true;
-    unsigned char* ws; unsigned char* dob; const float* x; const float* w0; const float* a0;
+    unsigned char* ws; unsigned char* dob; const float* x; const float* w0; const float* a0; const float* gf;
     __device__ __forceinline__ void operator()(const f32x4 (&acc)[2][2][4][2], const Unit& u, int wr, int wc, int fr, int fq) const {
         const int row0 = u.pm * BM + wr * 64 + fr, cb = u.pn * BM + wc * 32 + 8 * fq;
 #pragma unroll
@@ -127,11 +128,14 @@
                     } else if (mode == 5) {
                         const float* xp = x + row * DM + col; float* op = (float*)dob + row * DM + col;
                         const f32x4 x0 = *(const f32x4*)xp, x1 = *(const f32x4*)(xp + 4);
-                        *(f32x4*)op = x0 + v0; *(f32x4*)(op + 4) = x1 + v1;
+                        const f32x4 h0 = x0 + v0, h1v = x1 + v1;
+                        *(f32x4*)op = h0; *(f32x4*)(op + 4) = h1v;
+                        const f32x4 g0 = *(const f32x4*)(gf + col), g1 = *(const f32x4*)(gf + col + 4);
+                        store8((bf16_t*)(ws + OFF_XN2) + row * DM + col, h0 * g0, h1v * g1);
                     } else {
                         store8((bf16_t*)(ws + OFF_Q) + row * DM + col, v0, v1);
                     }
-                    asm volatile("" ::: "memory");
+                    if (mode == 1 || mode == 3 || mode == 4 || mode == 5) asm volatile("" ::: "memory");
                 }
             }
     }
@@ -264,12 +268,11 @@
     }
 }
 
-__device__ void phase_prep(const KP& p, LAS unsigned char* lds) {
-    const int tid = tid_l(), lane = tid & 63, G = gridDim.x, bid = blockIdx.x;
+__device__ void weight_transposes(const KP& p, LAS unsigned char* lds, int j0, int j1, int gw, int nw) {
+    const int tid = tid_l(), lane = tid & 63;
     unsigned char* ws = p.ws;
-    rmsnorm_rows(p.x, p.g_mix, (bf16_t*)(ws + OFF_XN), bid * 8 + (tid >> 6), G * 8, lane);
     LAS float* tile = (LAS float*)lds + (tid >> 6) * (64 * 65 + 16);
-    for (int j = bid * 8 + (tid >> 6); j < 8960; j += G * 8) {
+    for (int j = j0 + gw; j < j1; j += nw) {
         const float* src; bf16_t* dst; int ld = 2048, ldd, c0, nv = 64, rt, kt;
         if (j < 5888) { rt = j >> 5; kt = j & 31; src = p.w_in; ld = 11720; dst = (bf16_t*)(ws + OFF_WINT); ldd = 2048;
             if (rt < 64) c0 = 64 * rt; else if (rt < 119) c0 = 4104 + 64 * (rt - 64); else if (rt == 119) { c0 = 4096; nv = 8; } else c0 = 7624 + 64 * (rt - 120); }
@@ -279,7 +282,14 @@
         else { const int q = j - 7936; rt = q >> 5; kt = q & 31; src = p.w_query; dst = (bf16_t*)(ws + OFF_WQT); ldd = 2048; c0 = rt * 64; }
         tr_tile(src, ld, c0, nv, kt * 64, dst, ldd, rt * 64, kt * 64, tile, lane);
     }
-    const int gt = bid * 512 + tid, gn = G * 512;
+}
+
+__device__ void phase_prep(const KP& p, LAS unsigned char* lds) {
+    const int tid = tid_l(), lane = tid & 63, G = gridDim.x, bid = blockIdx.x;
+    unsigned char* ws = p.ws;
+    rmsnorm_rows(p.x, p.g_mix, (bf16_t*)(ws + OFF_XN), bid * 8 + (tid >> 6), G * 8, lane);
+    weight_transposes(p, lds, 0, 5888, bid * 8 + (tid >> 6), G * 8);
+    const int gt = bid_l() * 512 + tid, gn = G * 512;
     bf16_t* WAT = (bf16_t*)(ws + OFF_WAT);
     for (int i = gt; i < 2048 * 256; i += gn) { const int r = i >> 8, k = i & 255; float v = 0.f;
         if (r < 1024) { if (k < 96) v = p.w2[k * 1024 + r]; } else { if (k >= 96 && k < 192) v = p.a2[(k - 96) * 1024 + (r - 1024)]; }
@@ -296,7 +306,7 @@
 __device__ void phase_lora_prep(const KP& p) {
     const bf16_t* PR = (const bf16_t*)(p.ws + OFF_PR);
     bf16_t* AL = (bf16_t*)((unsigned char*)p.out + DO_ALORA);
-    const int gt = blockIdx.x * 512 + threadIdx.x, gn = gridDim.x * 512;
+    const int gt = bid_l() * 512 + tid_l(), gn = gridDim.x * 512;
     for (int i = gt; i < NT * 64; i += gn) {
         const int tok = i >> 6, g = i & 63;
         u32x4 o = (u32x4){0u, 0u, 0u, 0u};
@@ -368,14 +378,14 @@
 }
 
 constexpr size_t OFF_YRAW = OFF_WINT, OFF_BON = OFF_WINT + 32 * MiB;
-struct RwOps { f32x4 a0, q0, w0, b0, k0; float v, v2, br, kr; };
+struct RwOps { f32x4 a0, q0, w0, b0, k0; f32x2_t vA, vB; float br, kr; };
 __device__ __forceinline__ f32x2_t lo2(f32x4 v) { return __builtin_shufflevector(v, v, 0, 1); }
 __device__ __forceinline__ f32x2_t hi2(f32x4 v) { return __builtin_shufflevector(v, v, 2, 3); }
 __device__ __forceinline__ f32x2_t fma2(f32x2_t a, f32x2_t b, f32x2_t c) { return __builtin_elementwise_fma(a, b, c); }
 __device__ void rwkv_scan(const KP& p, int blk, LAS unsigned char* lds) {
     const int tid0 = tid_l();
     const int bh = blk >> 1, half = blk & 1, b = bh >> 4, h = bh & 15;
-    constexpr int BUFB = 53760;
+    constexpr int BUFB = 61952;
     const bf16_t* PR = (const bf16_t*)(p.ws + OFF_PR);
     const bf16_t* WLOG = (const bf16_t*)((const unsigned char*)p.out + DO_WLOG);
     const bf16_t* AG = (const bf16_t*)((const unsigned char*)p.out + DO_AG);
@@ -388,9 +398,9 @@
         __syncthreads();
         for (int c = 0; c < 128; ++c) {
             const LAS float* bp = (const LAS float*)(lds + (c & 1) * BUFB);
-            LAS float* yb = (LAS float*)(lds + (c & 1) * BUFB + 49408);
+            LAS float* yb = (LAS float*)(lds + (c & 1) * BUFB + 57600);
 #define RW_LD(O, s) do { const LAS float* q_ = bp + (s) * 64 + j4; O.a0 = *(const LAS f32x4*)(q_); O.b0 = *(const LAS f32x4*)(q_ + 2048); O.w0 = *(const LAS f32x4*)(q_ + 4096); O.k0 = *(const LAS f32x4*)(q_ + 6144); \
-            O.q0 = *(const LAS f32x4*)(q_ + 8192); O.v = bp[10240 + (s) * 64 + rowA]; O.v2 = bp[10240 + (s) * 64 + rowB]; O.br = bp[12288 + (s)]; O.kr = bp[12320 + (s)]; } while (0)
+            O.q0 = *(const LAS f32x4*)(q_ + 8192); O.vA = *(const LAS f32x2_t*)(bp + 10240 + ((s) * 64 + rowA) * 2); O.vB = *(const LAS f32x2_t*)(bp + 10240 + ((s) * 64 + rowB) * 2); O.br = bp[14336 + (s)]; O.kr = bp[14368 + (s)]; } while (0)
 #define RW_STEP(O, s) do { \
             f32x2_t paA = A0 * lo2(O.a0), pyA = A0 * lo2(O.q0), paB = B0 * lo2(O.a0), pyB = B0 * lo2(O.q0); \
             paA = fma2(A1, hi2(O.a0), paA); pyA = fma2(A1, hi2(O.q0), pyA); paB = fma2(B1, hi2(O.a0), paB); pyB = fma2(B1, hi2(O.q0), pyB); \
@@ -399,18 +409,16 @@
             saA += dppf<0x4E>(saA); saB += dppf<0x4E>(saB); yyA += dppf<0x4E>(yyA); yyB += dppf<0x4E>(yyB); \
             saA += dppf<0x141>(saA); saB += dppf<0x141>(saB); yyA += dppf<0x141>(yyA); yyB += dppf<0x141>(yyB); \
             saA += dppf<0x140>(saA); saB += dppf<0x140>(saB); yyA += dppf<0x140>(yyA); yyB += dppf<0x140>(yyB); \
-            const f32x2_t sA2 = (f32x2_t){saA, saA}, vA2 = (f32x2_t){O.v, O.v}, sB2 = (f32x2_t){saB, saB}, vB2 = (f32x2_t){O.v2, O.v2}; \
+            const f32x2_t sA2 = (f32x2_t){saA, saA}, vA2 = O.vA, sB2 = (f32x2_t){saB, saB}, vB2 = O.vB; \
             A0 = fma2(A0, lo2(O.w0), fma2(vA2, lo2(O.k0), sA2 * lo2(O.b0))); A1 = fma2(A1, hi2(O.w0), fma2(vA2, hi2(O.k0), sA2 * hi2(O.b0))); \
             B0 = fma2(B0, lo2(O.w0), fma2(vB2, lo2(O.k0), sB2 * lo2(O.b0))); B1 = fma2(B1, hi2(O.w0), fma2(vB2, hi2(O.k0), sB2 * hi2(O.b0))); \
-            if ((tid0 & 15) == 0) { yb[(s) * 32 + rlA] = yyA + saA * O.br + O.v * O.kr; yb[(s) * 32 + rlB] = yyB + saB * O.br + O.v2 * O.kr; } } while (0)
-            RwOps o0, o1;
-            RW_LD(o0, 0);
-#pragma unroll 1
-            for (int s = 0; s < 32; s += 2) {
-                RW_LD(o1, s + 1);
-                RW_STEP(o0, s);
-                { const int sn = (s + 2 < 32) ? s + 2 : 31; RW_LD(o0, sn); }
-                RW_STEP(o1, s + 1);
+            if ((tid0 & 15) == 0) { yb[(s) * 32 + rlA] = yyA + saA * O.br + O.vA.x * O.kr; yb[(s) * 32 + rlB] = yyB + saB * O.br + O.vB.x * O.kr; } } while (0)
+            RwOps o[3];
+            RW_LD(o[0], 0); RW_LD(o[1], 1);
+#pragma unroll
+            for (int s = 0; s < 32; ++s) {
+                if (s + 2 < 32) RW_LD(o[(s + 2) % 3], s + 2);
+                RW_STEP(o[s % 3], s);
             }
 #undef RW_LD
 #undef RW_STEP
@@ -421,21 +429,23 @@
         float mur[8], muk[8], muv[8], kkc[8], kac[8], rkc[8];
 #pragma unroll
         for (int e = 0; e < 8; ++e) { mur[e] = p.mu[ch + e]; muk[e] = p.mu[1024 + ch + e]; muv[e] = p.mu[2048 + ch + e]; kkc[e] = p.k_k[ch + e]; kac[e] = p.k_a[ch + e]; rkc[e] = p.r_k[ch + e]; }
+        u32x4 r4, k4, v4, pr4, pk4, pv4, w4, a4;
+#define RWH_LOAD(cn_) do { const int t_ = (cn_) * 32 + tt; const size_t tok_ = tokbase + t_; const bf16_t* pr_ = PR + tok_ * LDPR + ch; \
+            r4 = *(const u32x4*)pr_; k4 = *(const u32x4*)(pr_ + 1024); v4 = *(const u32x4*)(pr_ + 2048); \
+            pr4 = (u32x4){0u, 0u, 0u, 0u}; pk4 = pr4; pv4 = pr4; \
+            if (t_ > 0) { pr4 = *(const u32x4*)(pr_ - LDPR); pk4 = *(const u32x4*)(pr_ - LDPR + 1024); pv4 = *(const u32x4*)(pr_ - LDPR + 2048); } \
+            w4 = *(const u32x4*)(WLOG + tok_ * 1024 + ch); a4 = *(const u32x4*)(AG + tok_ * 1024 + ch); } while (0)
+        RWH_LOAD(0);
         for (int c = -1; c < 128; ++c) {
             if (c >= 1) {
-                const LAS float* yb = (const LAS float*)(lds + ((c - 1) & 1) * BUFB + 49408);
+                const LAS float* yb = (const LAS float*)(lds + ((c - 1) & 1) * BUFB + 57600);
                 const int r4 = (ht & 7) * 4; const f32x4 y4 = *(const LAS f32x4*)(yb + tt * 32 + r4);
                 u32x2 ov; ov.x = cvt_pk_bf16(y4[0], y4[1]); ov.y = cvt_pk_bf16(y4[2], y4[3]);
                 *(u32x2*)(YRAW + (tokbase + (size_t)(c - 1) * 32 + tt) * 1024 + h * 64 + 32 * half + r4) = ov;
             }
             if (c + 1 < 128) {
-                const int cn = c + 1, t = cn * 32 + tt; const size_t tok = tokbase + t;
+                const int cn = c + 1; const size_t tok = tokbase + cn * 32 + tt;
                 LAS float* bp = (LAS float*)(lds + (cn & 1) * BUFB);
-                const bf16_t* pr_ = PR + tok * LDPR + ch;
-                const u32x4 r4 = *(const u32x4*)pr_, k4 = *(const u32x4*)(pr_ + 1024), v4 = *(const u32x4*)(pr_ + 2048);
-                u32x4 pr4 = (u32x4){0u, 0u, 0u, 0u}, pk4 = pr4, pv4 = pr4;
-                if (t > 0) { pr4 = *(const u32x4*)(pr_ - LDPR); pk4 = *(const u32x4*)(pr_ - LDPR + 1024); pv4 = *(const u32x4*)(pr_ - LDPR + 2048); }
-                const u32x4 w4 = *(const u32x4*)(WLOG + tok * 1024 + ch), a4 = *(const u32x4*)(AG + tok * 1024 + ch);
                 float r[8], k[8], v[8], kk[8], av[8], dec[8];
                 float n2 = 0.f;
 #pragma unroll
@@ -458,13 +468,15 @@
                 LAS float* q_ = bp + tt * 64 + cg8;
 #pragma unroll
                 for (int i = 0; i < 2; ++i) { *(LAS f32x4*)(q_ + 4 * i) = oa[i]; *(LAS f32x4*)(q_ + 2048 + 4 * i) = ob[i]; *(LAS f32x4*)(q_ + 4096 + 4 * i) = ow[i]; *(LAS f32x4*)(q_ + 6144 + 4 * i) = ok[i];
-                    *(LAS f32x4*)(q_ + 8192 + 4 * i) = oq[i]; *(LAS f32x4*)(q_ + 10240 + 4 * i) = ovv[i]; }
-                if ((ht & 7) == 0) { bp[12288 + tt] = br; bp[12320 + tt] = kr; if (half == 0) BON[tok * 16 + h] = bon; }
+                    *(LAS f32x4*)(q_ + 8192 + 4 * i) = oq[i];
+                    *(LAS f32x4*)(bp + 10240 + (tt * 64 + cg8 + 4 * i) * 2) = (f32x4){ovv[i][0], ovv[i][0], ovv[i][1], ovv[i][1]}; *(LAS f32x4*)(bp + 10240 + (tt * 64 + cg8 + 4 * i + 2) * 2) = (f32x4){ovv[i][2], ovv[i][2], ovv[i][3], ovv[i][3]}; }
+                if ((ht & 7) == 0) { bp[14336 + tt] = br; bp[14368 + tt] = kr; if (half == 0) BON[tok * 16 + h] = bon; }
+                if (cn + 1 < 128) RWH_LOAD(cn + 1);
             }
             __syncthreads();
         }
         {
-            const LAS float* yb = (const LAS float*)(lds + (127 & 1) * BUFB + 49408);
+            const LAS float* yb = (const LAS float*)(lds + (127 & 1) * BUFB + 57600);
             const int r4 = (ht & 7) * 4; const f32x4 y4 = *(const LAS f32x4*)(yb + tt * 32 + r4);
             u32x2 ov; ov.x = cvt_pk_bf16(y4[0], y4[1]); ov.y = cvt_pk_bf16(y4[2], y4[3]);
             *(u32x2*)(YRAW + (tokbase + (size_t)127 * 32 + tt) * 1024 + h * 64 + 32 * half + r4) = ov;
@@ -472,11 +484,12 @@
     }
 }
 
+#undef RWH_LOAD
 __device__ void phase_rwkv_post(const KP& p) {
     const bf16_t* PR = (const bf16_t*)(p.ws + OFF_PR);
     const bf16_t* GG = (const bf16_t*)((const unsigned char*)p.out + DO_GG);
     bf16_t* YR = (bf16_t*)(p.ws + OFF_YRAW); const float* BON = (const float*)(p.ws + OFF_BON);
-    const int gt = blockIdx.x * 512 + tid_l(), gn = gridDim.x * 512;
+    const int gt = bid_l() * 512 + tid_l(), gn = gridDim.x * 512;
     for (int i = gt; i < NT * 256; i += gn) {
         const int tok = i >> 8, h = (i >> 4) & 15, ch = h * 64 + (i & 15) * 4;
         const u32x2 y2 = *(const u32x2*)(YR + (size_t)tok * 1024 + ch), v2 = *(const u32x2*)(PR + (size_t)tok * LDPR + 2048 + ch), g2 = *(const u32x2*)(GG + (size_t)tok * 1024 + ch);
@@ -677,6 +690,12 @@
     }
 }
 
+__device__ __forceinline__ float gelu_erf(float v) {
+    const float av = fabsf(v), t = __builtin_amdgcn_rcpf(av * 0.2316418882f + 1.0f);
+    float q = t * 0.5307027145f + (-0.7265760135f); q = q * t + 0.7107068705f; q = q * t + (-0.142248368f); q = q * t + 0.127414796f; q = q * t;
+    const float m = v * (q * __builtin_amdgcn_exp2f((v * v) * (-0.72134752044f)));
+    return v < 0.f ? m : v - m;
+}
 __device__ void phase_peer(const KP& p, LAS unsigned char* lds) {
     const int tid = tid_l(), lane = tid & 63, w = tid >> 6, fr = lane & 15, fq = lane >> 4;
     LAS unsigned* KEYS = (LAS unsigned*)lds;
@@ -689,15 +708,13 @@
     const float* SCU = (const float*)(p.ws + OFF_SCU); const float* SCV = (const float*)(p.ws + OFF_SCV);
     float* out = p.out;
     LAS int* IJ = (LAS int*)(lds + 65536);
-    int ci[4], cj[4]; bool cv[4];
-#pragma unroll
-    for (int m = 0; m < 4; ++m) { const int e = m * 16 + fr; int i = 0, base = 0;
-        for (; i < 16; ++i) { const int cnt = 16 / (i + 1); if (e < base + cnt) break; base += cnt; }
-        cv[m] = i < 16; ci[m] = cv[m] ? i : 0; cj[m] = cv[m] ? e - base : 0;
-        if (w == 0 && fq == 0) IJ[e] = cv[m] ? ci[m] * 16 + cj[m] : 0; }
-    const int pp_ = w >> 2, ntb = (w & 3) * 2;
+    if (w == 0 && fq == 0) {
+#pragma unroll
+        for (int m = 0; m < 4; ++m) { const int e = m * 16 + fr; int i = 0, base = 0;
+            for (; i < 16; ++i) { const int cnt = 16 / (i + 1); if (e < base + cnt) break; base += cnt; }
+            IJ[e] = (i < 16) ? i * 16 + (e - base) : 0; }
+    }
     __syncthreads();
-    LAS float* xs = (LAS float*)(lds + 66048) + w * 2048;
     LAS int* PERM = (LAS int*)(lds + 65792);
     {
         v16f_t ta, tb;
@@ -712,6 +729,10 @@
     __syncthreads();
     for (int tile = blockIdx.x; tile < NT / 32; tile += gridDim.x) {
         const int tk0 = tile * 32;
+        int tl_ = tid; asm volatile("" : "+v"(tl_));
+        const int lane = tl_ & 63, w = tl_ >> 6, fr = lane & 15, fq = lane >> 4;
+        const int pp_ = w >> 2, ntb = (w & 3) * 2;
+        LAS float* xs = (LAS float*)(lds + 66048) + w * 2048;
         bf16x8 bfr[2][4];
 #pragma unroll
         for (int n = 0; n < 2; ++n)
@@ -776,8 +797,9 @@
                 unsigned cnd[4];
 #pragma unroll
                 for (int m = 0; m < 4; ++m) {
-                    const float v1 = unordf((unsigned)__shfl((int)top[0], rb + ci[m]) & ~0x7Fu), v2 = unordf((unsigned)__shfl((int)top[1], rb + cj[m]) & ~0x7Fu);
-                    cnd[m] = cv[m] ? ((ordf(v1 + v2) & ~0x3Fu) | (unsigned)(m * 16 + fr)) : 0u;
+                    const int ij_ = IJ[m * 16 + fr];
+                    const float v1 = unordf((unsigned)__shfl((int)top[0], rb + (ij_ >> 4)) & ~0x7Fu), v2 = unordf((unsigned)__shfl((int)top[1], rb + (ij_ & 15)) & ~0x7Fu);
+                    cnd[m] = (m * 16 + fr < 50) ? ((ordf(v1 + v2) & ~0x3Fu) | (unsigned)(m * 16 + fr)) : 0u;
                 }
                 unsigned best = 0u;
                 for (int it = 0; it < 16; ++it) {
@@ -791,17 +813,20 @@
                 const float bv = unordf(best & ~0x3Fu);
                 const int e1 = __shfl((int)top[0], rb + (ij >> 4)) & 0x7F, e2 = __shfl((int)top[1], rb + (ij & 15)) & 0x7F;
                 const float mx = __shfl(bv, rb);
-                const float ev = __expf(bv - mx);
-                const float sum = red16(ev);
-                TI[tokl * 128 + h * 16 + fr] = e1 * 128 + e2; TG[tokl * 128 + h * 16 + fr] = ev / sum;
+                TI[tokl * 128 + h * 16 + fr] = e1 * 128 + e2; TG[tokl * 128 + h * 16 + fr] = bv - mx;
             }
             __syncthreads();
         }
         for (int q = 0; q < 4; ++q) {
             const int tokl = 4 * w + q; const size_t tok = (size_t)tk0 + tokl;
-#pragma unroll
-            for (int i = 0; i < 4; ++i) { const u32x4 x4 = *(const u32x4*)(XN2 + tok * DM + i * 512 + lane * 8);
-                *(LAS f32x4*)(xs + i * 512 + lane * 8) = (f32x4){bflo(x4[0]), bfhi(x4[0]), bflo(x4[1]), bfhi(x4[1])}; *(LAS f32x4*)(xs + i * 512 + lane * 8 + 4) = (f32x4){bflo(x4[2]), bfhi(x4[2]), bflo(x4[3]), bfhi(x4[3])}; }
+            { const float* hrow = out + tok * DM; f32x4 hr[8]; float ss0 = 0.f;
+#pragma unroll
+              for (int i = 0; i < 8; ++i) { hr[i] = *(const f32x4*)(hrow + i * 256 + lane * 4); ss0 += hr[i][0] * hr[i][0] + hr[i][1] * hr[i][1] + hr[i][2] * hr[i][2] + hr[i][3] * hr[i][3]; }
+              const float rt = rsqrtf(wave_sum(ss0) * (1.f / DM) + 1e-6f);
+#pragma unroll
+              for (int i = 0; i < 8; ++i) { const f32x4 g0 = *(const f32x4*)(p.g_ffn + i * 256 + lane * 4); *(LAS f32x4*)(xs + i * 256 + lane * 4) = hr[i] * g0 * rt; }
+#pragma unroll
+              for (int u = 0; u < 2; ++u) { const float ev = __expf(TG[tokl * 128 + u * 64 + lane] * rt); const float sum = red16(ev); TG[tokl * 128 + u * 64 + lane] = ev / sum; } }
             float xv[32], acc[32];
 #pragma unroll
             for (int m = 0; m < 32; ++m) { xv[m] = xs[32 * lane + PERM[m]]; acc[m] = 0.f; }
@@ -816,7 +841,7 @@
                 float d0 = 0.f, d1 = 0.f, d2 = 0.f, d3 = 0.f; \
                 _Pragma("unroll") for (int m = 0; m < 8; ++m) { d0 += xv[4 * m] * uf[4 * m]; d1 += xv[4 * m + 1] * uf[4 * m + 1]; d2 += xv[4 * m + 2] * uf[4 * m + 2]; d3 += xv[4 * m + 3] * uf[4 * m + 3]; } \
                 const float act = wave_sum((d0 + d1) + (d2 + d3)) * E.su; \
-                const float coef = E.gate * 0.5f * act * (1.f + erff(act * 0.70710678118f)) * E.sv; \
+                const float coef = E.gate * gelu_erf(act) * E.sv; \
                 const v32f_t vf = __builtin_amdgcn_cvt_scalef32_pk32_f32_fp6((v6u_t){E.v0.x, E.v0.y, E.v1.x, E.v1.y, E.v2.x, E.v2.y}, 1.0f); \
                 _Pragma("unroll") for (int m = 0; m < 32; ++m) acc[m] += coef * vf[m]; } while (0)
             {
@@ -835,14 +860,14 @@
             for (int m = 0; m < 32; ++m) xs[32 * lane + PERM[m]] = acc[m];
             float ss = 0.f;
             float* orow = out + tok * DM;
-            f32x4 hv[8];
-#pragma unroll
-            for (int i = 0; i < 8; ++i) { const f32x4 pa = *(const LAS f32x4*)(xs + i * 256 + lane * 4); const f32x4 h0 = *(const f32x4*)(orow + i * 256 + lane * 4);
-                hv[i] = pa + h0; ss += hv[i][0] * hv[i][0] + hv[i][1] * hv[i][1] + hv[i][2] * hv[i][2] + hv[i][3] * hv[i][3]; }
+#pragma unroll 4
+            for (int i = 0; i < 8; ++i) { const f32x4 hv = *(const LAS f32x4*)(xs + i * 256 + lane * 4) + *(const f32x4*)(orow + i * 256 + lane * 4);
+                *(LAS f32x4*)(xs + i * 256 + lane * 4) = hv; ss += hv[0] * hv[0] + hv[1] * hv[1] + hv[2] * hv[2] + hv[3] * hv[3]; }
             ss = wave_sum(ss);
             const float r = rsqrtf(ss * (1.f / DM) + 1e-6f);
-#pragma unroll
-            for (int i = 0; i < 8; ++i) { const f32x4 g0 = *(const f32x4*)(p.g_final + i * 256 + lane * 4); *(f32x4*)(orow + i * 256 + lane * 4) = hv[i] * r * g0; }
+#pragma unroll 4
+            for (int i = 0; i < 8; ++i) { const f32x4 hv = *(const LAS f32x4*)(xs + i * 256 + lane * 4);
+                const f32x4 g0 = *(const f32x4*)(p.g_final + i * 256 + lane * 4); *(f32x4*)(orow + i * 256 + lane * 4) = hv * r * g0; }
         }
         __syncthreads();
     }
@@ -917,7 +942,7 @@
     unsigned char* ws = p.ws; unsigned char* dob = (unsigned char*)p.out;
 
 #define RUN_GEMM(MODE, ...) do { unsigned char* ws = lp(p.ws); unsigned char* dob = lp((unsigned char*)p.out); const pg8::Gemm g_ = pg8::Gemm{__VA_ARGS__}; pg8::StaticOrder S_; S_.init(g_.M, g_.N, G, bid); \
-        const pg8::Epi<MODE> E_{ws, dob, p.x, p.w0, p.a0}; pg8::gemm_phase(lds, g_, S_, E_); } while (0)
+        const pg8::Epi<MODE> E_{ws, dob, p.x, p.w0, p.a0, p.g_ffn}; pg8::gemm_phase(lds, g_, S_, E_); } while (0)
     volatile LAS unsigned* xst = (volatile LAS unsigned*)(lds + 150512);
     if (threadIdx.x < 4) xst[threadIdx.x] = 0u;
     phase_prep(p, lds);
@@ -925,6 +950,7 @@
     const XcdBarrier xbar = xcd_barrier_post((unsigned*)(p.ws + OFF_XBAR), xst);
 #define XSYNC() do { xcd_barrier(xbar); asm volatile("" ::: "memory"); } while (0)
     RUN_GEMM(0, (const bf16_t*)(ws + OFF_XN), (const bf16_t*)(ws + OFF_WINT), NT, N1, 2048, 2048, 2048);
+    if (bid >= G / 2) weight_transposes(p, lds, 5888, 8960, (bid - G / 2) * 8 + (tid_l() >> 6), (G - G / 2) * 8);
     XSYNC();
     phase_lora_prep(p);
     XSYNC();
@@ -940,7 +966,7 @@
             while (__hip_atomic_load(cnt, __ATOMIC_RELAXED, __HIP_MEMORY_SCOPE_AGENT) < 128u) __builtin_amdgcn_s_sleep(2); }
         __syncthreads(); __builtin_amdgcn_fence(__ATOMIC_ACQUIRE, "agent");
         { unsigned char* ws = lp(p.ws); unsigned char* dob = lp((unsigned char*)p.out); const pg8::Gemm g_ = pg8::Gemm{(const bf16_t*)(ws + OFF_PM) + 3072, (const bf16_t*)(ws + OFF_PMT), NT, 2048, 1024, LDPM, 1024};
-          pg8::StaticOrder S_; S_.init(g_.M, g_.N, 128, bid - 128); const pg8::Epi<3> E_{ws, dob, p.x, p.w0, p.a0}; pg8::gemm_phase(lds, g_, S_, E_); }
+          pg8::StaticOrder S_; S_.init(g_.M, g_.N, 128, bid - 128); const pg8::Epi<3> E_{ws, dob, p.x, p.w0, p.a0, p.g_ffn}; pg8::gemm_phase(lds, g_, S_, E_); }
     }
     XSYNC();
     phase_rwkv_post(p);
@@ -948,8 +974,6 @@
     RUN_GEMM(4, (const bf16_t*)(ws + OFF_YR), (const bf16_t*)(ws + OFF_PRT), NT, 2048, 1024, 1024, 1024);
     XSYNC();
     RUN_GEMM(5, (const bf16_t*)(ws + OFF_PG), (const bf16_t*)(ws + OFF_WOT), NT, 2048, 2048, LDPG, 2048);
-    XSYNC();
-    phase_norm2(p);
     XSYNC();
     RUN_GEMM(6, (const bf16_t*)(ws + OFF_XN2), (const bf16_t*)(ws + OFF_WQT), NT, 2048, 2048, 2048, 2048);
     XSYNC();
```

New measurement: 3.122 ms. No clear change (-1.8%).
